# Optimization experiments

Measured on AMD Instinct MI355X. Metric: run time of the kernel, lower is better.

Reference implementation:

```python
"""Hybrid decoder layer: macaron SwiGLU pair around a gated parallel token-mixing block.

One layer computes
  x <- x + 1/2 * SwiGLU_1(RMSNorm(x))
  h  = RMSNorm(x)
  one combined projection h @ w_in -> [stick-breaking q,k,v | dilated q,k,v | memory-attn q | 3 branch gates]
  A: stick-breaking attention (6 heads, strictly causal, no softmax, no positions)
  B: LongNet dilated sliding-window softmax attention (3 groups x 2 heads with (w,d) = (128,1),(512,4),(2048,16)),
     QK-norm + shared T5 relative bias; the groups are combined per position by their softmax denominators
  C: cross-attention into 256 memory tokens (4 heads, QK-norm)
  each branch -> D_MODEL, merged by per-channel sigmoid gates from h, then one output projection
  x <- x + merged @ w_out
  x <- x + 1/2 * SwiGLU_2(RMSNorm(x))
Inputs: x (BATCH, SEQ, D_MODEL), mem (BATCH, 256, D_MODEL), weights. Output: (BATCH, SEQ, D_MODEL).
"""
import math
import jax
import jax.numpy as jnp
from jax import lax
import numpy as np

D_MODEL = 1024
BATCH = 4
SEQ = 8192
DEPTH = 1

HEAD_DIM = 64
N_SB_HEADS = 6
DIL_GROUPS = ((128, 1), (512, 4), (2048, 16))
HG = 2
N_DIL_HEADS = HG * len(DIL_GROUPS)
N_X_HEADS = 4
N_MEM = 256
D_FF = 2816
N_BUCKETS = 32
MAX_DISTANCE = 2048
Q_BLOCK = 128
EPS = 1e-6
N_BRANCH = 3
SB_W = N_SB_HEADS * HEAD_DIM
DIL_W = N_DIL_HEADS * HEAD_DIM
DIL_OUT_W = HG * HEAD_DIM
X_W = N_X_HEADS * HEAD_DIM
IN_COLS = 3 * SB_W + 3 * DIL_W + X_W + N_BRANCH * D_MODEL


def _rmsnorm(x, g):
    xf = x.astype(jnp.float32)
    y = xf * lax.rsqrt(jnp.mean(xf * xf, axis=-1, keepdims=True) + EPS)
    return (y * g.astype(jnp.float32)).astype(x.dtype)


def _swiglu(h, w_gu, w_down):
    a, b = jnp.split(h @ w_gu, 2, axis=-1)
    return (jax.nn.silu(a) * b) @ w_down


def _t5_bucket(dist):
    max_exact = N_BUCKETS // 2
    nf = jnp.maximum(dist, 1).astype(jnp.float32)
    large = max_exact + (jnp.log(nf / max_exact) / math.log(MAX_DISTANCE / max_exact)
                         * (N_BUCKETS - max_exact)).astype(jnp.int32)
    large = jnp.minimum(large, N_BUCKETS - 1)
    return jnp.where(dist < max_exact, dist, large)


def _stick_breaking(q, k, v):
    B, S, H, Dh = q.shape
    scale = 1.0 / math.sqrt(Dh)
    s_pos = jnp.arange(S, dtype=jnp.int32)

    def block(t0):
        qb = lax.dynamic_slice_in_dim(q, t0, Q_BLOCK, axis=1)
        z = jnp.einsum('bqhd,bkhd->bhqk', qb, k).astype(jnp.float32) * scale
        t = t0 + jnp.arange(Q_BLOCK, dtype=jnp.int32)
        causal = (s_pos[None, :] < t[:, None])[None, None]
        log_beta = jax.nn.log_sigmoid(z)
        log_keep = jnp.where(causal, jax.nn.log_sigmoid(-z), 0.0)
        after = lax.cumsum(log_keep, axis=3, reverse=True) - log_keep
        a = jnp.where(causal, jnp.exp(log_beta + after), 0.0)
        return jnp.einsum('bhqk,bkhd->bqhd', a.astype(v.dtype), v)

    starts = jnp.arange(S // Q_BLOCK, dtype=jnp.int32) * Q_BLOCK
    o = lax.map(block, starts)
    return o.transpose(1, 0, 2, 3, 4).reshape(B, S, H * Dh)


def _dilated_attention(q, k, v, rel_bias):
    B, S, _, Dh = q.shape
    qs = [q[:, :, g * HG:(g + 1) * HG] for g in range(len(DIL_GROUPS))]
    ks = [k[:, :, g * HG:(g + 1) * HG] for g in range(len(DIL_GROUPS))]
    vs = [v[:, :, g * HG:(g + 1) * HG] for g in range(len(DIL_GROUPS))]
    dists, biases = [], []
    for g, (w, d) in enumerate(DIL_GROUPS):
        dist = d * jnp.arange(w // d + 1, dtype=jnp.int32)
        dists.append(dist)
        tbl = rel_bias[:, g * HG:(g + 1) * HG].astype(jnp.float32)
        biases.append(tbl[_t5_bucket(dist)].T)

    def block(t0):
        t = t0 + jnp.arange(Q_BLOCK, dtype=jnp.int32)
        outs, lses = [], []
        for g in range(len(DIL_GROUPS)):
            qb = lax.dynamic_slice_in_dim(qs[g], t0, Q_BLOCK, axis=1)
            idx = t[:, None] - dists[g][None, :]
            valid = idx >= 0
            idx = jnp.maximum(idx, 0)
            kg = ks[g][:, idx]
            vg = vs[g][:, idx]
            logits = jnp.einsum('bqhd,bqkhd->bhqk', qb, kg).astype(jnp.float32)
            logits = logits + biases[g][None, :, None, :]
            logits = jnp.where(valid[None, None], logits, -jnp.inf)
            lse = jax.nn.logsumexp(logits, axis=-1)
            p = jnp.exp(logits - lse[..., None])
            outs.append(jnp.einsum('bhqk,bqkhd->bqhd', p.astype(vg.dtype), vg).astype(jnp.float32))
            lses.append(lse)
        wts = jax.nn.softmax(jnp.stack(lses, axis=0), axis=0)
        wts = wts.transpose(0, 1, 3, 2)[..., None]
        o = jnp.sum(wts * jnp.stack(outs, axis=0), axis=0)
        return o.astype(q.dtype).reshape(B, Q_BLOCK, HG * Dh)

    starts = jnp.arange(S // Q_BLOCK, dtype=jnp.int32) * Q_BLOCK
    o = lax.map(block, starts)
    return o.transpose(1, 0, 2, 3).reshape(B, S, HG * Dh)


def _memory_attention(q, mk, mv):
    B, S, H, Dh = q.shape
    logits = jnp.einsum('bshd,bmhd->bhsm', q, mk).astype(jnp.float32)
    p = jax.nn.softmax(logits, axis=-1)
    o = jnp.einsum('bhsm,bmhd->bshd', p.astype(mv.dtype), mv)
    return o.reshape(B, S, H * Dh)


def setup_inputs(seed: int = 0) -> dict:
    key = jax.random.key(seed)
    ks = jax.random.split(key, 24)
    f32 = jnp.float32

    def w(k, shape, fan_in, mult=1.0):
        return jax.random.normal(k, shape, f32) * (mult * fan_in ** -0.5)

    def gain(k, shape):
        return 1.0 + 0.05 * jax.random.normal(k, shape, f32)

    return {
        "x": jax.random.normal(ks[0], (BATCH, SEQ, D_MODEL), f32),
        "mem": jax.random.normal(ks[1], (BATCH, N_MEM, D_MODEL), f32),
        "rel_bias": 0.2 * jax.random.normal(ks[2], (N_BUCKETS, N_DIL_HEADS), f32),
        "ffn1_norm": gain(ks[3], (DEPTH, D_MODEL)),
        "ffn1_w_gu": w(ks[4], (DEPTH, D_MODEL, 2 * D_FF), D_MODEL),
        "ffn1_w_down": w(ks[5], (DEPTH, D_FF, D_MODEL), D_FF),
        "mix_norm": gain(ks[6], (DEPTH, D_MODEL)),
        "mem_norm": gain(ks[7], (DEPTH, D_MODEL)),
        "w_in": w(ks[8], (DEPTH, D_MODEL, IN_COLS), D_MODEL),
        "w_mem_kv": w(ks[9], (DEPTH, D_MODEL, 2 * X_W), D_MODEL),
        "dil_q_gain": gain(ks[10], (DEPTH, HEAD_DIM)),
        "dil_k_gain": gain(ks[11], (DEPTH, HEAD_DIM)),
        "x_q_gain": gain(ks[12], (DEPTH, HEAD_DIM)),
        "x_k_gain": gain(ks[13], (DEPTH, HEAD_DIM)),
        "w_br_sb": w(ks[14], (DEPTH, SB_W, D_MODEL), SB_W),
        "w_br_dil": w(ks[15], (DEPTH, DIL_OUT_W, D_MODEL), DIL_OUT_W),
        "w_br_x": w(ks[16], (DEPTH, X_W, D_MODEL), X_W),
        "w_out": w(ks[17], (DEPTH, D_MODEL, D_MODEL), D_MODEL),
        "ffn2_norm": gain(ks[18], (DEPTH, D_MODEL)),
        "ffn2_w_gu": w(ks[19], (DEPTH, D_MODEL, 2 * D_FF), D_MODEL),
        "ffn2_w_down": w(ks[20], (DEPTH, D_FF, D_MODEL), D_FF),
    }


def reference(x, mem, rel_bias, ffn1_norm, ffn1_w_gu, ffn1_w_down, mix_norm, mem_norm, w_in,
              w_mem_kv, dil_q_gain, dil_k_gain, x_q_gain, x_k_gain, w_br_sb, w_br_dil, w_br_x,
              w_out, ffn2_norm, ffn2_w_gu, ffn2_w_down):
    B, S, D = x.shape
    M = mem.shape[1]
    scale = 1.0 / math.sqrt(HEAD_DIM)
    split_at = [int(i) for i in np.cumsum([SB_W, SB_W, SB_W, DIL_W, DIL_W, DIL_W, X_W])]
    for l in range(DEPTH):
        x = x + 0.5 * _swiglu(_rmsnorm(x, ffn1_norm[l]), ffn1_w_gu[l], ffn1_w_down[l])

        h = _rmsnorm(x, mix_norm[l])
        proj = h @ w_in[l]
        q_sb, k_sb, v_sb, q_d, k_d, v_d, q_x, gates = jnp.split(proj, split_at, axis=-1)

        o_sb = _stick_breaking(q_sb.reshape(B, S, N_SB_HEADS, HEAD_DIM),
                               k_sb.reshape(B, S, N_SB_HEADS, HEAD_DIM),
                               v_sb.reshape(B, S, N_SB_HEADS, HEAD_DIM))

        qd = _rmsnorm(q_d.reshape(B, S, N_DIL_HEADS, HEAD_DIM), dil_q_gain[l]) * scale
        kd = _rmsnorm(k_d.reshape(B, S, N_DIL_HEADS, HEAD_DIM), dil_k_gain[l])
        o_dil = _dilated_attention(qd, kd, v_d.reshape(B, S, N_DIL_HEADS, HEAD_DIM), rel_bias)

        mn = _rmsnorm(mem, mem_norm[l])
        mk, mv = jnp.split(mn @ w_mem_kv[l], 2, axis=-1)
        mk = _rmsnorm(mk.reshape(B, M, N_X_HEADS, HEAD_DIM), x_k_gain[l])
        mv = mv.reshape(B, M, N_X_HEADS, HEAD_DIM)
        qx = _rmsnorm(q_x.reshape(B, S, N_X_HEADS, HEAD_DIM), x_q_gain[l]) * scale
        o_x = _memory_attention(qx, mk, mv)

        g = jax.nn.sigmoid(gates.astype(jnp.float32)).reshape(B, S, N_BRANCH, D).astype(x.dtype)
        merged = (g[:, :, 0] * (o_sb @ w_br_sb[l])
                  + g[:, :, 1] * (o_dil @ w_br_dil[l])
                  + g[:, :, 2] * (o_x @ w_br_x[l]))
        x = x + merged @ w_out[l]

        x = x + 0.5 * _swiglu(_rmsnorm(x, ffn2_norm[l]), ffn2_w_gu[l], ffn2_w_down[l])
    return x
```

## Files before the change

### kernel.hip

```cpp
#include <hip/hip_runtime.h>
#include <cstdint>
#include <cstdio>

constexpr int NB = 4, S = 8192, D = 1024, M = NB * S;
constexpr int FF = 2816, NGU = 2 * FF;
constexpr int HD = 64;
constexpr int NQKV = 2560, NGATE = 3072, INCOLS = NQKV + NGATE;
constexpr int QKVP = 2624;
constexpr int NMEM = 256, MROWS = NB * NMEM;
constexpr int NOC = 768;
constexpr float EPS = 1e-6f;
constexpr float LOG2E = 1.4426950408889634f;
constexpr float QSCALE = 0.125f * LOG2E;

typedef unsigned short bf16_t;
__device__ __forceinline__ float bf2f(bf16_t v) { return __uint_as_float(((unsigned)v) << 16); }
__device__ __forceinline__ bf16_t f2bf(float f) { unsigned u = __float_as_uint(f); return (bf16_t)((u + 0x7fffu + ((u >> 16) & 1u)) >> 16); }

constexpr size_t MiB = 1u << 20;
constexpr size_t WS_CTL = 0, CTL_ZERO_BYTES = 1 * MiB;
constexpr size_t WS_SS1 = 256 * 1024, WS_SS2 = 384 * 1024, WS_RSTD0 = 512 * 1024, WS_BIAS = 768 * 1024;
constexpr size_t WS_WGU1 = 2 * MiB, WS_WD1 = 13 * MiB, WS_WIN = 19 * MiB, WS_WGU2 = 30 * MiB, WS_WD2 = 41 * MiB, WS_WOUT = 47 * MiB, WS_WSB = 49 * MiB  , WS_WDIL = 51 * MiB, WS_WX = 52 * MiB, WS_WSB2 = 53 * MiB;
constexpr size_t WS_MK = 54 * MiB, WS_MVT = 55 * MiB;
constexpr size_t WS_XB = 64 * MiB;
constexpr size_t WS_BIG = 128 * MiB;
constexpr size_t WS_G = 296 * MiB;
constexpr size_t WS_END = 488 * MiB;
static_assert(WS_WGU1 + (size_t)NGU * D * 2 <= WS_WD1 && WS_WD1 + (size_t)D * FF * 2 <= WS_WIN && WS_WIN + (size_t)INCOLS * D * 2 <= WS_WGU2 && WS_WGU2 + (size_t)NGU * D * 2 <= WS_WD2 &&
              WS_WD2 + (size_t)D * FF * 2 <= WS_WOUT && WS_WOUT + (size_t)D * D * 2 <= WS_WSB && WS_XB + (size_t)M * D * 2 <= WS_BIG && WS_BIG + (size_t)M * QKVP * 2 <= WS_G && WS_G + (size_t)M * NGATE * 2 <= WS_END, "d_ws map");

__device__ const unsigned char T5B[3][129] = {
 {0,1,2,3,4,5,6,7,8,9,10,11,12,13,14,15,16,16,16,16,16,16,17,17,17,17,17,17,17,17,18,18,18,18,18,18,18,18,18,18,19,19,19,19,19,19,19,19,19,19,19,19,19,19,20,20,20,20,20,20,20,20,20,20,20,20,20,20,20,20,20,20,20,21,21,21,21,21,21,21,21,21,21,21,21,21,21,21,21,21,21,21,21,21,21,21,21,21,21,22,22,22,22,22,22,22,22,22,22,22,22,22,22,22,22,22,22,22,22,22,22,22,22,22,22,22,22,22,22},
 {0,4,8,12,16,16,17,17,18,18,19,19,19,19,20,20,20,20,20,21,21,21,21,21,21,22,22,22,22,22,22,22,22,22,23,23,23,23,23,23,23,23,23,23,23,23,24,24,24,24,24,24,24,24,24,24,24,24,24,24,24,24,25,25,25,25,25,25,25,25,25,25,25,25,25,25,25,25,25,25,25,25,25,26,26,26,26,26,26,26,26,26,26,26,26,26,26,26,26,26,26,26,26,26,26,26,26,26,26,26,26,26,26,27,27,27,27,27,27,27,27,27,27,27,27,27,27,27,27},
 {0,16,18,19,20,21,21,22,22,23,23,23,24,24,24,24,25,25,25,25,25,26,26,26,26,26,26,26,26,27,27,27,27,27,27,27,27,27,27,28,28,28,28,28,28,28,28,28,28,28,28,28,29,29,29,29,29,29,29,29,29,29,29,29,29,29,29,29,29,29,30,30,30,30,30,30,30,30,30,30,30,30,30,30,30,30,30,30,30,30,30,30,30,30,30,31,31,31,31,31,31,31,31,31,31,31,31,31,31,31,31,31,31,31,31,31,31,31,31,31,31,31,31,31,31,31,31,31,31}};

struct Ptrs {
    const float *x, *mem, *rel_bias, *ffn1_norm, *ffn1_w_gu, *ffn1_w_down, *mix_norm, *mem_norm, *w_in, *w_mem_kv,
                *dil_q_gain, *dil_k_gain, *x_q_gain, *x_k_gain, *w_br_sb, *w_br_dil, *w_br_x, *w_out, *ffn2_norm, *ffn2_w_gu, *ffn2_w_down;
    float* out; unsigned char* ws;
};

namespace nv {
__global__ void __launch_bounds__(256) rowprep(const float* x, bf16_t* XB, float* RSTD) {
    const int row = blockIdx.x * 4 + (threadIdx.x >> 6), lane = threadIdx.x & 63;
    const float* xr = x + (size_t)row * D; float s = 0.f;
    for (int c = lane; c < D; c += 64) { const float v = xr[c]; s += v * v; XB[(size_t)row * D + c] = f2bf(v); }
    for (int o = 1; o < 64; o <<= 1) s += __shfl_xor(s, o);
    if (lane == 0) RSTD[row] = 1.0f / sqrtf(s * (1.0f / D) + EPS);
}
__global__ void bias_tab(const float* rel_bias, float* BIAS) {
    const int i = threadIdx.x; if (i >= 129) return;
    for (int g = 0; g < 3; ++g) for (int hh = 0; hh < 2; ++hh) BIAS[(g * 2 + hh) * 129 + i] = rel_bias[T5B[g][i] * 6 + g * 2 + hh] * LOG2E;
}
__device__ __forceinline__ void tile_mm(float (&acc)[4][4], const bf16_t* A, int lda, const float* W, int ldw, int wcol, const float* gain, int K, int row0, float* sA, float* sB) {
    const int tid = threadIdx.x, ty = tid >> 4, tx = tid & 15;
    for (int k0 = 0; k0 < K; k0 += 16) {
        { const int r = tid >> 2, kk = (tid & 3) * 4; const bf16_t* ap = A + (size_t)(row0 + r) * lda + k0 + kk;
          for (int i = 0; i < 4; ++i) sA[(kk + i) * 65 + r] = bf2f(ap[i]); }
        { const int k = tid >> 4, n = (tid & 15) * 4; const float g = gain ? gain[k0 + k] : 1.0f; const float* wp = W + (size_t)(k0 + k) * ldw + wcol + n;
          for (int j = 0; j < 4; ++j) sB[k * 64 + n + j] = wp[j] * g; }
        __syncthreads();
#pragma unroll
        for (int k = 0; k < 16; ++k) { float a[4], b[4];
#pragma unroll
            for (int i = 0; i < 4; ++i) a[i] = sA[k * 65 + ty * 4 + i];
#pragma unroll
            for (int j = 0; j < 4; ++j) b[j] = sB[k * 64 + tx * 4 + j];
#pragma unroll
            for (int i = 0; i < 4; ++i)
#pragma unroll
                for (int j = 0; j < 4; ++j) acc[i][j] += a[i] * b[j]; }
        __syncthreads();
    }
}
#define NV_TILE_DECL __shared__ float sA[16 * 65]; __shared__ float sB[16 * 64]; const int tid = threadIdx.x, ty = tid >> 4, tx = tid & 15; const int row0 = blockIdx.y * 64, col0 = blockIdx.x * 64;
#define NV_ZERO(a) for (int i = 0; i < 4; ++i) for (int j = 0; j < 4; ++j) a[i][j] = 0.f;

__global__ void __launch_bounds__(256) ffn_up(const bf16_t* A, const float* W, const float* gain, const float* RSTD, const float* SS, bf16_t* H) {
    NV_TILE_DECL; float a[4][4], b[4][4]; NV_ZERO(a); NV_ZERO(b);
    tile_mm(a, A, D, W, NGU, col0, gain, D, row0, sA, sB);
    tile_mm(b, A, D, W, NGU, FF + col0, gain, D, row0, sA, sB);
    for (int i = 0; i < 4; ++i) { const int row = row0 + ty * 4 + i; const float r = RSTD ? RSTD[row] : 1.0f / sqrtf(SS[row] * (1.0f / D) + EPS);
        for (int j = 0; j < 4; ++j) { const float av = a[i][j] * r, bv = b[i][j] * r; const float h = av / (1.0f + __expf(-av)) * bv; H[(size_t)row * FF + col0 + tx * 4 + j] = f2bf(h); } }
}
__global__ void __launch_bounds__(256) gemm_res(const bf16_t* A, int lda, int K, const float* W, const float* res, float alpha, float* out, bf16_t* XB, float* SS) {
    NV_TILE_DECL; float a[4][4]; NV_ZERO(a);
    tile_mm(a, A, lda, W, D, col0, nullptr, K, row0, sA, sB);
    for (int i = 0; i < 4; ++i) { const int row = row0 + ty * 4 + i; float s = 0.f;
        for (int j = 0; j < 4; ++j) { const size_t o = (size_t)row * D + col0 + tx * 4 + j; const float v = res[o] + alpha * a[i][j]; out[o] = v; if (XB) XB[o] = f2bf(v); s += v * v; }
        if (SS) { s += __shfl_xor(s, 1); s += __shfl_xor(s, 2); s += __shfl_xor(s, 4); s += __shfl_xor(s, 8); if (tx == 0) atomicAdd(SS + row, s); } }
}
__global__ void __launch_bounds__(256) win(const bf16_t* A, const float* W, const float* gain, const float* SS, const float* gq, const float* gk, const float* gxq, bf16_t* QKV, bf16_t* G) {
    NV_TILE_DECL; float a[4][4]; NV_ZERO(a);
    tile_mm(a, A, D, W, INCOLS, col0, gain, D, row0, sA, sB);
    const int head = col0 / 64;
    for (int i = 0; i < 4; ++i) { const int row = row0 + ty * 4 + i; const float r = 1.0f / sqrtf(SS[row] * (1.0f / D) + EPS); float s = 0.f;
        for (int j = 0; j < 4; ++j) { a[i][j] *= r; s += a[i][j] * a[i][j]; }
        s += __shfl_xor(s, 1); s += __shfl_xor(s, 2); s += __shfl_xor(s, 4); s += __shfl_xor(s, 8);
        const float hr = 1.0f / sqrtf(s * (1.0f / HD) + EPS);
        for (int j = 0; j < 4; ++j) { const int d = tx * 4 + j; float v = a[i][j];
            if (head >= 40) { G[(size_t)row * NGATE + (col0 - NQKV) + d] = f2bf(1.0f / (1.0f + __expf(-v))); continue; }
            if (head < 6) v *= QSCALE;
            else if (head >= 18 && head < 24) v = v * hr * gq[d] * QSCALE;
            else if (head >= 24 && head < 30) v = v * hr * gk[d];
            else if (head >= 36) v = v * hr * gxq[d] * QSCALE;
            QKV[(size_t)row * NQKV + col0 + d] = f2bf(v); } }
}
__global__ void __launch_bounds__(512) memkv(const float* mem, const float* gmem, const float* W, const float* gxk, bf16_t* MK, bf16_t* MVT) {
    __shared__ float sx[D]; __shared__ float red[8];
    const int row = blockIdx.x, tid = threadIdx.x, lane = tid & 63, w = tid >> 6; float s = 0.f;
    for (int c = tid; c < D; c += 512) { const float v = mem[(size_t)row * D + c]; s += v * v; sx[c] = v * gmem[c]; }
    for (int o = 1; o < 64; o <<= 1) s += __shfl_xor(s, o);
    if (lane == 0) red[w] = s; __syncthreads();
    float tot = 0.f; for (int i = 0; i < 8; ++i) tot += red[i];
    const float r = 1.0f / sqrtf(tot * (1.0f / D) + EPS);
    float acc = 0.f; for (int k = 0; k < D; ++k) acc += sx[k] * W[(size_t)k * 512 + tid];
    acc *= r;
    const int b = row / NMEM, m = row % NMEM, head = w & 3, d = lane;
    if (w < 4) { float q = acc * acc; for (int o = 1; o < 64; o <<= 1) q += __shfl_xor(q, o);
        MK[(size_t)row * 256 + head * 64 + d] = f2bf(acc / sqrtf(q * (1.0f / HD) + EPS) * gxk[d]); }
    else MVT[((size_t)(b * 4 + head) * 64 + d) * NMEM + m] = f2bf(acc);
}
__device__ __forceinline__ void load_row64(float (&v)[64], const bf16_t* p) {
    const uint4* p4 = (const uint4*)p;
#pragma unroll
    for (int i = 0; i < 8; ++i) { const uint4 u = p4[i]; const unsigned w[4] = {u.x, u.y, u.z, u.w};
#pragma unroll
        for (int j = 0; j < 4; ++j) { v[i * 8 + j * 2] = __uint_as_float(w[j] << 16); v[i * 8 + j * 2 + 1] = __uint_as_float(w[j] & 0xffff0000u); } }
}
__global__ void __launch_bounds__(64) sb_attn(const bf16_t* QKV, bf16_t* OC) {
    const int t = blockIdx.x * 64 + threadIdx.x, h = blockIdx.y, b = blockIdx.z;
    float q[64], o[64]; load_row64(q, QKV + (size_t)(b * S + t) * NQKV + h * 64);
#pragma unroll
    for (int d = 0; d < 64; ++d) o[d] = 0.f;
    float after = 0.f;
    for (int s = blockIdx.x * 64 + 62; s >= 0; --s) {
        const bf16_t* kp = QKV + (size_t)(b * S + s) * NQKV + 384 + h * 64; const bf16_t* vp = kp + 384;
        float kv[64]; load_row64(kv, kp); float z = 0.f;
#pragma unroll
        for (int d = 0; d < 64; ++d) z += q[d] * kv[d];
        const float e = exp2f(-fabsf(z)), l2 = log2f(1.0f + e), sp = fmaxf(z, 0.f) + l2, lb = z - sp;
        const bool on = s < t; const float a = on ? exp2f(lb + after) : 0.f; if (on) after -= sp;
        load_row64(kv, vp);
#pragma unroll
        for (int d = 0; d < 64; ++d) o[d] += a * kv[d];
    }
    bf16_t* op = OC + (size_t)(b * S + t) * NOC + h * 64;
#pragma unroll
    for (int d = 0; d < 64; ++d) op[d] = f2bf(o[d]);
}
__global__ void __launch_bounds__(64) dil_attn(const bf16_t* QKV, const float* BIAS, bf16_t* OC) {
    const int t = blockIdx.x * 64 + threadIdx.x, hh = blockIdx.y, b = blockIdx.z;
    float o[64];
#pragma unroll
    for (int d = 0; d < 64; ++d) o[d] = 0.f;
    float mx = -1e30f, Z = 0.f;
    for (int g = 0; g < 3; ++g) { const int dl = g == 0 ? 1 : (g == 1 ? 4 : 16); const int head = g * 2 + hh;
        float q[64]; load_row64(q, QKV + (size_t)(b * S + t) * NQKV + 1152 + head * 64);
        for (int i = 0; i <= 128; ++i) { const int pos = t - dl * i; if (pos < 0) break;
            const bf16_t* kp = QKV + (size_t)(b * S + pos) * NQKV + 1536 + head * 64; float kv[64]; load_row64(kv, kp); float z = 0.f;
#pragma unroll
            for (int d = 0; d < 64; ++d) z += q[d] * kv[d];
            z += BIAS[(g * 2 + hh) * 129 + i];
            const float mn = fmaxf(mx, z), al = exp2f(mx - mn), p = exp2f(z - mn); mx = mn; Z = Z * al + p;
            load_row64(kv, kp + 384);
#pragma unroll
            for (int d = 0; d < 64; ++d) o[d] = o[d] * al + p * kv[d]; } }
    const float rz = 1.0f / Z; bf16_t* op = OC + (size_t)(b * S + t) * NOC + 384 + hh * 64;
#pragma unroll
    for (int d = 0; d < 64; ++d) op[d] = f2bf(o[d] * rz);
}
__global__ void __launch_bounds__(64) mem_attn(const bf16_t* QKV, const bf16_t* MK, const bf16_t* MVT, bf16_t* OC) {
    const int t = blockIdx.x * 64 + threadIdx.x, head = blockIdx.y, b = blockIdx.z;
    float q[64], o[64]; load_row64(q, QKV + (size_t)(b * S + t) * NQKV + 2304 + head * 64);
#pragma unroll
    for (int d = 0; d < 64; ++d) o[d] = 0.f;
    float mx = -1e30f, Z = 0.f;
    for (int m = 0; m < NMEM; ++m) { float kv[64]; load_row64(kv, MK + (size_t)(b * NMEM + m) * 256 + head * 64); float z = 0.f;
#pragma unroll
        for (int d = 0; d < 64; ++d) z += q[d] * kv[d];
        const float mn = fmaxf(mx, z), al = exp2f(mx - mn), p = exp2f(z - mn); mx = mn; Z = Z * al + p;
#pragma unroll
        for (int d = 0; d < 64; ++d) o[d] = o[d] * al + p * bf2f(MVT[((size_t)(b * 4 + head) * 64 + d) * NMEM + m]); }
    const float rz = 1.0f / Z; bf16_t* op = OC + (size_t)(b * S + t) * NOC + 512 + head * 64;
#pragma unroll
    for (int d = 0; d < 64; ++d) op[d] = f2bf(o[d] * rz);
}
__global__ void __launch_bounds__(256) merge(const bf16_t* OC, const float* Wsb, const float* Wdil, const float* Wx, bf16_t* G) {
    NV_TILE_DECL; float a0[4][4], a1[4][4], a2[4][4]; NV_ZERO(a0); NV_ZERO(a1); NV_ZERO(a2);
    tile_mm(a0, OC, NOC, Wsb, D, col0, nullptr, 384, row0, sA, sB);
    tile_mm(a1, OC + 384, NOC, Wdil, D, col0, nullptr, 128, row0, sA, sB);
    tile_mm(a2, OC + 512, NOC, Wx, D, col0, nullptr, 256, row0, sA, sB);
    for (int i = 0; i < 4; ++i) { const int row = row0 + ty * 4 + i;
        for (int j = 0; j < 4; ++j) { bf16_t* gp = G + (size_t)row * NGATE + col0 + tx * 4 + j;
            const float v = bf2f(gp[0]) * a0[i][j] + bf2f(gp[D]) * a1[i][j] + bf2f(gp[2 * D]) * a2[i][j]; gp[0] = f2bf(v); } }
}
}

namespace pg8 {
#define PG8_LAS __attribute__((address_space(3)))
typedef short bf16x8 __attribute__((ext_vector_type(8)));
typedef float f32x4 __attribute__((ext_vector_type(4)));
typedef float f32x2 __attribute__((ext_vector_type(2)));
typedef unsigned u32x4 __attribute__((ext_vector_type(4)));
typedef unsigned u32x2 __attribute__((ext_vector_type(2)));
constexpr int BM = 256, BK = 64, HALF = 128, HTB = HALF * BK * 2  , STAGE_BYTES = 8 * HTB, NXCD = 8, WGM = 8;

__host__ __device__ __forceinline__ int lds_byte(int r, int c) { const int st = (r >> 4) * 2 + (c >> 5), rr = r & 15, cc = c & 31, ob = rr * 64 + cc * 2; return st * 1024 + (ob ^ (((ob >> 9) & 1) << 5)); }
__host__ __device__ __forceinline__ void stage_rc(int b, int& R, int& C) { const int st = b / 1024, sb = b % 1024, swz = sb ^ (((sb >> 9) & 1) << 5); R = (st >> 1) * 16 + swz / 64; C = (st & 1) * 32 + (swz % 64) / 2; }
__host__ __device__ __forceinline__ int perm32(int rho) { const int n = rho >> 4, i = rho & 15; return 8 * (i >> 2) + 4 * n + (i & 3); }

struct Unit { int pm, pn; };
struct Gemm { const bf16_t* A; const bf16_t* Bt; int M, N, K, lda; };

struct StaticOrder {
    int nM, nN, nwg, G, c;
    __host__ __device__ void init(int M_, int N_, int G_, int c_) { nM = M_ / BM; nN = N_ / BM; nwg = nM * nN; G = G_; c = c_; }
    __host__ __device__ bool next(int i, Unit& u) const {
        const long L = (long)i * G + c; if (L >= nwg) return false;
        int wgid = (int)L; { const int q = nwg / NXCD, r = nwg % NXCD, xcd = wgid % NXCD, off = wgid / NXCD; wgid = (xcd < r ? xcd * (q + 1) : r * (q + 1) + (xcd - r) * q) + off; }
        const int nig = WGM * nN, gid = wgid / nig, fm = gid * WGM, gsz = (nM - fm) < WGM ? (nM - fm) : WGM;
        u.pm = fm + ((wgid % nig) % gsz); u.pn = (wgid % nig) / gsz; return true;
    }
};

typedef float f32x2_t __attribute__((ext_vector_type(2))); typedef __bf16 bf16x2_t __attribute__((ext_vector_type(2)));
__device__ __forceinline__ unsigned cvt_pk_bf16(float lo, float hi) { const f32x2_t v = {lo, hi}; return __builtin_bit_cast(unsigned, __builtin_convertvector(v, bf16x2_t)); }
__device__ __forceinline__ float fast_sigmoid(float v) { return __builtin_amdgcn_rcpf(1.0f + __builtin_amdgcn_exp2f(-LOG2E * v)); }
__device__ __forceinline__ float row_rstd(const float* rstd, const float* ss, int row) { return rstd ? rstd[row] : __builtin_amdgcn_rsqf(ss[row] * (1.0f / D) + EPS); }

struct EpiFfnUp {
    static constexpr bool PERM = true, FOLD = false, EPI_TWICE = false, EPI_DRY = false; static constexpr int TOUCH = 0;
    bf16_t* H; const float* rstd; const float* ss;
    __device__ __forceinline__ void operator()(const f32x4 (&acc)[2][2][4][2], const Unit& u, int wr, int wc, int fr, int fq) const {
        const int row0 = u.pm * BM + wr * 64 + fr, col0 = u.pn * 128 + wc * 32 + 8 * fq;
#pragma unroll
        for (int ai = 0; ai < 2; ++ai)
#pragma unroll
            for (int m = 0; m < 4; ++m) { const int row = row0 + ai * HALF + m * 16; const float r = row_rstd(rstd, ss, row); float h[8];
#pragma unroll
                for (int n = 0; n < 2; ++n)
#pragma unroll
                    for (int i = 0; i < 4; ++i) { const float a = acc[ai][0][m][n][i] * r, b = acc[ai][1][m][n][i] * r; h[n * 4 + i] = a * fast_sigmoid(a) * b; }
                u32x4 w; w.x = cvt_pk_bf16(h[0], h[1]); w.y = cvt_pk_bf16(h[2], h[3]); w.z = cvt_pk_bf16(h[4], h[5]); w.w = cvt_pk_bf16(h[6], h[7]);
                *(u32x4*)(H + (size_t)row * FF + col0) = w; }
    }
};
template <bool RES_BF16, bool OUT_F32, bool OUT_BF16> struct EpiRes {
    static constexpr bool PERM = false, FOLD = false, EPI_TWICE = false, EPI_DRY = false;
    static constexpr int TOUCH = 0;
    const float* resf; const bf16_t* resb; float* out; bf16_t* xb; float* ss; float alpha;
    __device__ __forceinline__ void touch(const Unit& u, int k, int wid, int lane, PG8_LAS unsigned char* lds) const {
        const int L = wid * (RES_BF16 ? 128 : 256) + k * 64 + lane, row = RES_BF16 ? (L >> 2) : (L >> 3), seg = RES_BF16 ? (L & 3) : (L & 7);
        const char* src = RES_BF16 ? (const char*)(resb + (size_t)(u.pm * BM + row) * D + u.pn * BM + seg * 64) : (const char*)(resf + (size_t)(u.pm * BM + row) * D + u.pn * BM + seg * 32);
        __builtin_amdgcn_global_load_lds((const unsigned*)src, (PG8_LAS unsigned*)(lds + 131072 + 2048 + wid * 256), 4, 0, 0);
    }
    __device__ __forceinline__ void operator()(const f32x4 (&acc)[2][2][4][2], const Unit& u, int wr, int wc, int fr, int fq) const {
        const int row0 = u.pm * BM + wr * 64 + fr, col0 = u.pn * BM + wc * 32 + 4 * fq;
#pragma unroll
        for (int ai = 0; ai < 2; ++ai) {
            f32x4 rvf[RES_BF16 ? 1 : 4][2][2]; u32x2 rvb[RES_BF16 ? 4 : 1][2][2];
#pragma unroll
            for (int m = 0; m < 4; ++m) { const size_t off = (size_t)(row0 + ai * HALF + m * 16) * D + col0;
#pragma unroll
                for (int bj = 0; bj < 2; ++bj)
#pragma unroll
                    for (int n = 0; n < 2; ++n) { if (RES_BF16) rvb[m][bj][n] = *(const u32x2*)(resb + off + bj * HALF + n * 16); else rvf[m][bj][n] = *(const f32x4*)(resf + off + bj * HALF + n * 16); } }
            asm volatile("" ::: "memory");
#pragma unroll
            for (int m = 0; m < 4; ++m) { const int row = row0 + ai * HALF + m * 16; const size_t off = (size_t)row * D + col0; float s = 0.f;
#pragma unroll
                for (int bj = 0; bj < 2; ++bj)
#pragma unroll
                    for (int n = 0; n < 2; ++n) {
                        f32x4 rv;
                        if (RES_BF16) { const u32x2 w = rvb[m][bj][n]; rv = (f32x4){__uint_as_float(w.x << 16), __uint_as_float(w.x & 0xffff0000u), __uint_as_float(w.y << 16), __uint_as_float(w.y & 0xffff0000u)}; }
                        else rv = rvf[m][bj][n];
                        const f32x4 o = rv + acc[ai][bj][m][n] * alpha;
                        if (OUT_F32) *(f32x4*)(out + off + bj * HALF + n * 16) = o;
                        s += (o[0] * o[0] + o[1] * o[1]) + (o[2] * o[2] + o[3] * o[3]);
                        if (OUT_BF16) { u32x2 w; w.x = cvt_pk_bf16(o[0], o[1]); w.y = cvt_pk_bf16(o[2], o[3]); *(u32x2*)(xb + off + bj * HALF + n * 16) = w; } }
                if (ss) { s += __shfl_xor(s, 16); s += __shfl_xor(s, 32); if (fq == 0) atomicAdd(ss + row, s); } }
            asm volatile("" ::: "memory"); }
    }
};
struct EpiWin {
    static constexpr bool PERM = true, FOLD = false, EPI_TWICE = false, EPI_DRY = false; static constexpr int TOUCH = 0;
    bf16_t* QKV; bf16_t* G; const float* ss1; const float *gq, *gk, *gxq; bf16_t* dry; bf16_t* drybase;
    __device__ __forceinline__ void operator()(const f32x4 (&acc)[2][2][4][2], const Unit& u, int wr, int wc, int fr, int fq) const {
        const int row0 = u.pm * BM + wr * 64 + fr;
        if (u.pn >= 10) {
            const int col0 = (u.pn - 10) * BM + wc * 64 + 8 * fq;
#pragma unroll
            for (int ai = 0; ai < 2; ++ai)
#pragma unroll
                for (int m = 0; m < 4; ++m) { const int row = row0 + ai * HALF + m * 16; const float r = row_rstd(nullptr, ss1, row);
#pragma unroll
                    for (int bj = 0; bj < 2; ++bj) { const f32x4 v0 = acc[ai][bj][m][0] * r, v1 = acc[ai][bj][m][1] * r; u32x4 w;
                        w.x = cvt_pk_bf16(v0[0], v0[1]); w.y = cvt_pk_bf16(v0[2], v0[3]); w.z = cvt_pk_bf16(v1[0], v1[1]); w.w = cvt_pk_bf16(v1[2], v1[3]);
                        *(u32x4*)(dry ? dry + ((fr + 16 * fq) * 8) : G + (size_t)row * NGATE + col0 + bj * 32) = w; } }
            return;
        }
        const int head = 4 * u.pn + wc;
        const bool norm = (head >= 18 && head < 30) || head >= 36;
        const float* gain = (head >= 18 && head < 24) ? gq : (head >= 24 && head < 30) ? gk : (head >= 36) ? gxq : nullptr;
        const float cs = (head < 6 || (head >= 18 && head < 24) || head >= 36) ? QSCALE : 1.0f;
        f32x4 mul[2][2];
#pragma unroll
        for (int bj = 0; bj < 2; ++bj)
#pragma unroll
            for (int n = 0; n < 2; ++n) { f32x4 g = {1.f, 1.f, 1.f, 1.f}; if (gain) g = *(const f32x4*)(gain + 32 * bj + 8 * fq + 4 * n); mul[bj][n] = g * cs; }
#pragma unroll
        for (int ai = 0; ai < 2; ++ai)
#pragma unroll
            for (int m = 0; m < 4; ++m) { const int row = row0 + ai * HALF + m * 16; const float r = row_rstd(nullptr, ss1, row); f32x4 v[2][2]; float s = 0.f;
#pragma unroll
                for (int bj = 0; bj < 2; ++bj)
#pragma unroll
                    for (int n = 0; n < 2; ++n) { v[bj][n] = acc[ai][bj][m][n] * r; const f32x4 t = v[bj][n]; s += (t[0] * t[0] + t[1] * t[1]) + (t[2] * t[2] + t[3] * t[3]); }
                float hr = 1.0f;
                if (norm) { s += __shfl_xor(s, 16); s += __shfl_xor(s, 32); hr = __builtin_amdgcn_rsqf(s * (1.0f / HD) + EPS); }
#pragma unroll
                for (int bj = 0; bj < 2; ++bj) { const f32x4 v0 = v[bj][0] * mul[bj][0] * hr, v1 = v[bj][1] * mul[bj][1] * hr; u32x4 w;
                    w.x = cvt_pk_bf16(v0[0], v0[1]); w.y = cvt_pk_bf16(v0[2], v0[3]); w.z = cvt_pk_bf16(v1[0], v1[1]); w.w = cvt_pk_bf16(v1[2], v1[3]);
                    *(u32x4*)(dry ? dry + ((fr + 16 * fq) * 8) : QKV + (size_t)row * QKVP + head * 64 + bj * 32 + 8 * fq) = w; } }
    }
};
template <int STEP> struct EpiBranch {
    static constexpr bool PERM = false, FOLD = false, EPI_TWICE = false, EPI_DRY = false; static constexpr int TOUCH = 0;
    bf16_t* G; bf16_t* macc;
    static __device__ __forceinline__ f32x4 up4(u32x2 w) { return (f32x4){__uint_as_float(w.x << 16), __uint_as_float(w.x & 0xffff0000u), __uint_as_float(w.y << 16), __uint_as_float(w.y & 0xffff0000u)}; }
    __device__ __forceinline__ void operator()(const f32x4 (&acc)[2][2][4][2], const Unit& u, int wr, int wc, int fr, int fq) const {
        const int row0 = u.pm * BM + wr * 64 + fr, col0 = u.pn * BM + wc * 32 + 4 * fq;
#pragma unroll
        for (int ai = 0; ai < 2; ++ai) {
            u32x2 gw[4][2][2], mw[STEP > 0 ? 4 : 1][2][2];
#pragma unroll
            for (int m = 0; m < 4; ++m) { const int row = row0 + ai * HALF + m * 16;
#pragma unroll
                for (int bj = 0; bj < 2; ++bj)
#pragma unroll
                    for (int n = 0; n < 2; ++n) { const int col = col0 + bj * HALF + n * 16; gw[m][bj][n] = *(const u32x2*)(G + (size_t)row * NGATE + col + STEP * D);
                        if (STEP > 0) mw[m][bj][n] = *(const u32x2*)(macc + (size_t)row * D + col); } }
            asm volatile("" ::: "memory");
#pragma unroll
            for (int m = 0; m < 4; ++m) { const int row = row0 + ai * HALF + m * 16;
#pragma unroll
                for (int bj = 0; bj < 2; ++bj)
#pragma unroll
                    for (int n = 0; n < 2; ++n) { const int col = col0 + bj * HALF + n * 16;
                        f32x4 g = up4(gw[m][bj][n]);
#pragma unroll
                        for (int i = 0; i < 4; ++i) g[i] = fast_sigmoid(g[i]);
                        f32x4 v = g * acc[ai][bj][m][n];
                        if (STEP > 0) v += up4(mw[m][bj][n]);
                        u32x2 w; w.x = cvt_pk_bf16(v[0], v[1]); w.y = cvt_pk_bf16(v[2], v[3]);
                        if (STEP < 2) *(u32x2*)(macc + (size_t)row * D + col) = w; else *(u32x2*)(G + (size_t)row * NGATE + col) = w; } }
            asm volatile("" ::: "memory"); }
    }
};
struct EpiMerge {
    static constexpr bool PERM = false, FOLD = true, EPI_TWICE = false, EPI_DRY = false; static constexpr int TOUCH = 0;
    static constexpr int F1 = 6, F2 = 8, NT = 12;
    bf16_t* G;
    static __device__ __forceinline__ f32x4 ldg(const bf16_t* p) { const u32x2 w = *(const u32x2*)p;
        f32x4 g = {__uint_as_float(w.x << 16), __uint_as_float(w.x & 0xffff0000u), __uint_as_float(w.y << 16), __uint_as_float(w.y & 0xffff0000u)};
#pragma unroll
        for (int i = 0; i < 4; ++i) g[i] = fmaxf(g[i], 1e-20f);
        return g; }
    __device__ __forceinline__ void fold(f32x4 (&acc)[2][2][4][2], const Unit& u, int step, int wr, int wc, int fr, int fq) const {
        int ln; asm volatile("v_mbcnt_lo_u32_b32 %0, -1, 0\n\tv_mbcnt_hi_u32_b32 %0, -1, %0" : "=v"(ln));
        const int row0 = u.pm * BM + wr * 64 + (ln & 15), col0 = u.pn * BM + wc * 32 + 4 * (ln >> 4);
#pragma unroll
        for (int ai = 0; ai < 2; ++ai)
#pragma unroll
            for (int m = 0; m < 4; ++m) { const bf16_t* gp = G + (unsigned)((row0 + ai * HALF + m * 16) * NGATE + col0 + step * D);
#pragma unroll
                for (int bj = 0; bj < 2; ++bj)
#pragma unroll
                    for (int n = 0; n < 2; ++n) { const f32x4 ga = ldg(gp + bj * HALF + n * 16), gb = ldg(gp + D + bj * HALF + n * 16); f32x4 r;
#pragma unroll
                        for (int i = 0; i < 4; ++i) r[i] = ga[i] * __builtin_amdgcn_rcpf(gb[i]);
                        acc[ai][bj][m][n] *= r; }
                asm volatile("" ::: "memory"); }
    }
    __device__ __forceinline__ void operator()(const f32x4 (&acc)[2][2][4][2], const Unit& u, int wr, int wc, int fr, int fq) const {
        int ln; asm volatile("v_mbcnt_lo_u32_b32 %0, -1, 0\n\tv_mbcnt_hi_u32_b32 %0, -1, %0" : "=v"(ln));
        const int row0 = u.pm * BM + wr * 64 + (ln & 15), col0 = u.pn * BM + wc * 32 + 4 * (ln >> 4);
#pragma unroll
        for (int ai = 0; ai < 2; ++ai)
#pragma unroll
            for (int m = 0; m < 4; ++m) { bf16_t* gp = G + (unsigned)((row0 + ai * HALF + m * 16) * NGATE + col0);
#pragma unroll
                for (int bj = 0; bj < 2; ++bj)
#pragma unroll
                    for (int n = 0; n < 2; ++n) { const f32x4 v = acc[ai][bj][m][n] * ldg(gp + 2 * D + bj * HALF + n * 16);
                        u32x2 w; w.x = cvt_pk_bf16(v[0], v[1]); w.y = cvt_pk_bf16(v[2], v[3]); *(u32x2*)(gp + bj * HALF + n * 16) = w; }
                asm volatile("" ::: "memory"); }
    }
};

template <class Epi, class Sched>
__device__ __forceinline__ void gemm_phase(PG8_LAS unsigned char* lds, const Gemm g, const Sched& S, const Epi& E, const int wid  ) {
    int lane; asm volatile("v_mbcnt_lo_u32_b32 %0, -1, 0\n\tv_mbcnt_hi_u32_b32 %0, -1, %0" : "=v"(lane));
    const int tid = wid * 64 + lane, wr = wid >> 2, wc = wid & 3, fr = lane & 15, fq = lane >> 4;
    const int K = g.K, nt = K / BK, lda = g.lda;
    unsigned voffA[2], voffB[2];
#pragma unroll
    for (int i = 0; i < 2; ++i) { int R, C; stage_rc(tid * 16 + i * 8192, R, C); const int Rb = Epi::PERM ? ((R & ~31) + perm32(R & 31)) : R;
        voffA[i] = (unsigned)(R * lda + C) * 2u; voffB[i] = (unsigned)(Rb * K + C) * 2u; }
    const size_t kstep = (size_t)(BK * 2);
    const size_t hsA = (size_t)HALF * lda * 2, hsB = (size_t)HALF * K * 2;
    const size_t tsA = 2 * hsA, tsB = 2 * hsB;
    const unsigned ldsw = (unsigned)wid * 1024u;
    const int aoff = lds_byte(wr * 64 + fr, fq * 8), boff = lds_byte(wc * 32 + fr, fq * 8);
#define PG8_SA(b, h) (((b) * 2 + (h)) * HTB)
#define PG8_SB(b, h) ((4 + (b) * 2 + (h)) * HTB)
#define PG8_STAGE(bufoff, gbase, voff) do { _Pragma("unroll") for (int _i = 0; _i < 2; ++_i) \
        __builtin_amdgcn_global_load_lds((const unsigned*)((const char*)(gbase) + (voff)[_i]), (PG8_LAS unsigned*)(lds + (bufoff) + ldsw + _i * 8192), 16, 0, 0); } while (0)
    PG8_LAS const unsigned char* ldsA = lds + aoff; PG8_LAS const unsigned char* ldsB = lds + 4 * HTB + boff;
    asm volatile("" : "+v"(ldsA), "+v"(ldsB));
#define PG8_LDA(dst, b, h) do { _Pragma("unroll") for (int m = 0; m < 4; ++m) _Pragma("unroll") for (int k = 0; k < 2; ++k) dst[m][k] = *(const PG8_LAS bf16x8*)(ldsA + ((b) * 2 + (h)) * HTB + m * 2048 + k * 1024); } while (0)
#define PG8_LDB(dst, b, h) do { _Pragma("unroll") for (int n = 0; n < 2; ++n) _Pragma("unroll") for (int k = 0; k < 2; ++k) dst[n][k] = *(const PG8_LAS bf16x8*)(ldsB + ((b) * 2 + (h)) * HTB + n * 2048 + k * 1024); } while (0)
#define PG8_MMA(ai, bj, At, Bt) do { __builtin_amdgcn_s_setprio(1); _Pragma("unroll") for (int m = 0; m < 4; ++m) _Pragma("unroll") for (int n = 0; n < 2; ++n) _Pragma("unroll") for (int k = 0; k < 2; ++k) \
        acc[ai][bj][m][n] = __builtin_amdgcn_mfma_f32_16x16x32_bf16(Bt[n][k], At[m][k], acc[ai][bj][m][n], 0, 0, 0); __builtin_amdgcn_s_setprio(0); } while (0)
#define PG8_WAIT_V(n) asm volatile("s_waitcnt vmcnt(" #n ")" ::: "memory")
#define PG8_WAIT_L(n) asm volatile("s_waitcnt lgkmcnt(" #n ")" ::: "memory")
#define PG8_BAR __builtin_amdgcn_s_barrier()
#define PG8_SCHED __builtin_amdgcn_sched_barrier(0)
#define PG8_KTILE2(t) do { \
            const bool last = (t == nt - 2); \
            const char* a1 = cA + (size_t)(t + 1) * kstep; \
            const char* a2 = last ? nA : cA + (size_t)(t + 2) * kstep; const char* b2 = last ? nB : cB + (size_t)(t + 2) * kstep; \
            const char* a3 = a2 + kstep; const char* b3 = b2 + kstep; \
            PG8_LDB(B0, 0, 0); PG8_LDB(B1, 0, 1); PG8_SCHED; PG8_LDA(At, 0, 0); PG8_STAGE(PG8_SA(1, 1), a1 + hsA, voffA); \
            PG8_WAIT_V(8); PG8_WAIT_L(0); PG8_BAR; PG8_MMA(0, 0, At, B0); PG8_MMA(0, 1, At, B1); PG8_BAR; PG8_SCHED; \
            PG8_LDA(At, 0, 1); PG8_STAGE(PG8_SB(0, 0), b2, voffB); PG8_STAGE(PG8_SB(0, 1), b2 + hsB, voffB); PG8_STAGE(PG8_SA(0, 0), a2, voffA); \
            PG8_WAIT_V(8); PG8_WAIT_L(0); PG8_BAR; PG8_MMA(1, 0, At, B0); PG8_MMA(1, 1, At, B1); PG8_BAR; PG8_SCHED; \
            PG8_LDB(B0, 1, 0); PG8_LDB(B1, 1, 1); PG8_SCHED; PG8_LDA(At, 1, 0); PG8_STAGE(PG8_SA(0, 1), a2 + hsA, voffA); \
            PG8_WAIT_V(8); PG8_WAIT_L(0); PG8_BAR; PG8_MMA(0, 0, At, B0); PG8_MMA(0, 1, At, B1); PG8_BAR; PG8_SCHED; \
            PG8_LDA(At, 1, 1); PG8_STAGE(PG8_SB(1, 0), b3, voffB); PG8_STAGE(PG8_SB(1, 1), b3 + hsB, voffB); PG8_STAGE(PG8_SA(1, 0), a3, voffA); \
            PG8_WAIT_V(8); PG8_WAIT_L(0); PG8_BAR; PG8_MMA(1, 0, At, B0); PG8_MMA(1, 1, At, B1); PG8_BAR; PG8_SCHED; \
        } while (0)
    Unit cur, nxt; int ui = 0;
    if (!S.next(0, cur)) return;
    f32x4 acc[2][2][4][2];
#pragma unroll
    for (int a = 0; a < 2; ++a)
#pragma unroll
        for (int b = 0; b < 2; ++b)
#pragma unroll
            for (int m = 0; m < 4; ++m)
#pragma unroll
                for (int n = 0; n < 2; ++n) acc[a][b][m][n] = (f32x4){0.f, 0.f, 0.f, 0.f};
    bf16x8 At[4][2], B0[2][2], B1[2][2];
    const char* cA = (const char*)g.A + (size_t)cur.pm * tsA; const char* cB = (const char*)g.Bt + (size_t)cur.pn * tsB;
    PG8_STAGE(PG8_SB(0, 0), cB, voffB); PG8_STAGE(PG8_SB(0, 1), cB + hsB, voffB); PG8_STAGE(PG8_SA(0, 0), cA, voffA); PG8_STAGE(PG8_SA(0, 1), cA + hsA, voffA);
    if (wr == 1) PG8_BAR;
    PG8_WAIT_V(2); PG8_BAR;
    PG8_STAGE(PG8_SB(1, 0), cB + kstep, voffB); PG8_STAGE(PG8_SA(1, 0), cA + kstep, voffA); PG8_STAGE(PG8_SB(1, 1), cB + hsB + kstep, voffB);
    PG8_WAIT_V(6); PG8_BAR;
    for (;;) {
        const bool has_next = S.next(ui + 1, nxt);
        const char* nA = has_next ? (const char*)g.A + (size_t)nxt.pm * tsA : cA; const char* nB = has_next ? (const char*)g.Bt + (size_t)nxt.pn * tsB : cB;
        if constexpr (Epi::FOLD) {
            static_assert(Epi::NT == 12 && Epi::F1 == 6 && Epi::F2 == 8, "the fold walk below is written out for K = 384 | 128 | 256");
            PG8_KTILE2(0); PG8_KTILE2(2); PG8_KTILE2(4);
            PG8_SCHED; E.fold(acc, cur, 0, wr, wc, fr, fq); PG8_SCHED;
            PG8_KTILE2(6);
            PG8_SCHED; E.fold(acc, cur, 1, wr, wc, fr, fq); PG8_SCHED;
            PG8_KTILE2(8); PG8_KTILE2(10);
        } else {
            for (int t = 0; t < nt; t += 2) { if constexpr (Epi::TOUCH > 0) { if (t < 2 * Epi::TOUCH) E.touch(cur, t >> 1, wid, lane, lds); } PG8_KTILE2(t); }
        }
        if (wr == 0) PG8_BAR;
        E(acc, cur, wr, wc, fr, fq);
        if constexpr (Epi::EPI_TWICE) { asm volatile("" ::: "memory"); E(acc, cur, wr, wc, fr, fq); }
        if constexpr (Epi::EPI_DRY) { asm volatile("" ::: "memory"); Epi E2 = E; E2.dry = E.drybase + (size_t)(blockIdx.x * 8 + wid) * 512; E2(acc, cur, wr, wc, fr, fq); }
        if (!has_next) break;
#pragma unroll
        for (int a = 0; a < 2; ++a)
#pragma unroll
            for (int b = 0; b < 2; ++b)
#pragma unroll
                for (int m = 0; m < 4; ++m)
#pragma unroll
                    for (int n = 0; n < 2; ++n) acc[a][b][m][n] = (f32x4){0.f, 0.f, 0.f, 0.f};
        cur = nxt; cA = nA; cB = nB; ++ui;
        if (wr == 1) PG8_BAR;
    }
    PG8_WAIT_V(0);
    PG8_BAR;
#undef PG8_SA
#undef PG8_SB
#undef PG8_STAGE
#undef PG8_LDA
#undef PG8_LDB
#undef PG8_MMA
#undef PG8_WAIT_V
#undef PG8_WAIT_L
#undef PG8_BAR
#undef PG8_SCHED
#undef PG8_KTILE2
}
}

namespace att {
#define ATT_LAS __attribute__((address_space(3)))
typedef short bf16x8 __attribute__((ext_vector_type(8)));
typedef short s16x4 __attribute__((ext_vector_type(4)));
typedef float f32x16 __attribute__((ext_vector_type(16)));
typedef unsigned u32x2 __attribute__((ext_vector_type(2)));
typedef unsigned u32x4 __attribute__((ext_vector_type(4)));
constexpr int KSTRIDE = 144, KSTAGE = 32 * KSTRIDE;
constexpr int VSTRIDE = 192, VSTAGE = 32 * VSTRIDE;
constexpr int WSTAGE = KSTAGE + VSTAGE;
constexpr int TBLN = 132;
constexpr int LDS_TBL = 0, LDS_VST = 4096, LDS_BYTES = LDS_VST + 8 * WSTAGE;
constexpr float NEG = -1e30f;
__device__ __forceinline__ int crow(int r, int hi) { return (r & 3) + 8 * (r >> 2) + 4 * hi; }
typedef float f32x2_t __attribute__((ext_vector_type(2))); typedef __bf16 bf16x2_t __attribute__((ext_vector_type(2)));
__device__ __forceinline__ unsigned cvtpk(float lo, float hi) { const f32x2_t v = {lo, hi}; return __builtin_bit_cast(unsigned, __builtin_convertvector(v, bf16x2_t)); }

__device__ __forceinline__ void load_frag4(bf16x8 (&f)[4], const bf16_t* rowp, int hi) {
#pragma unroll
    for (int d0 = 0; d0 < 4; ++d0) f[d0] = *(const bf16x8*)(rowp + d0 * 16 + hi * 8);
}
__device__ __forceinline__ f32x16 qk_tile(const bf16x8 (&kf)[4], const bf16x8 (&qf)[4]) {
    f32x16 s = {0.f, 0.f, 0.f, 0.f, 0.f, 0.f, 0.f, 0.f, 0.f, 0.f, 0.f, 0.f, 0.f, 0.f, 0.f, 0.f};
#pragma unroll
    for (int d0 = 0; d0 < 4; ++d0) s = __builtin_amdgcn_mfma_f32_32x32x16_bf16(kf[d0], qf[d0], s, 0, 0, 0);
    return s;
}
struct TileRegs { u32x4 k[4], v[4]; };
template <class KRow, class VRow> __device__ __forceinline__ void load_tile(TileRegs& t, KRow krow, VRow vrow, int lane) {
#pragma unroll
    for (int j = 0; j < 4; ++j) { const int r = 8 * j + (lane >> 3); t.k[j] = *(const u32x4*)(krow(r) + (lane & 7) * 8); t.v[j] = *(const u32x4*)(vrow(r) + (lane & 7) * 8); }
}
__device__ __forceinline__ void stage_tile(ATT_LAS unsigned char* st, const TileRegs& t, int lane) {
#pragma unroll
    for (int j = 0; j < 4; ++j) { const int r = 8 * j + (lane >> 3);
        *(ATT_LAS u32x4*)(st + r * KSTRIDE + (lane & 7) * 16) = t.k[j]; *(ATT_LAS u32x4*)(st + KSTAGE + r * VSTRIDE + (lane & 7) * 16) = t.v[j]; }
}
__device__ __forceinline__ void read_kfrag(bf16x8 (&kf)[4], ATT_LAS const unsigned char* st, int lane) {
    ATT_LAS const unsigned char* p = st + (lane & 31) * KSTRIDE + (lane >> 5) * 16;
#pragma unroll
    for (int d0 = 0; d0 < 4; ++d0) kf[d0] = *(ATT_LAS const bf16x8*)(p + d0 * 32);
}
typedef short v4i16_t __attribute__((ext_vector_type(4)));
__device__ __forceinline__ s16x4 vtr(ATT_LAS const unsigned char* p) { return __builtin_bit_cast(s16x4, __builtin_amdgcn_ds_read_tr16_b64_v4i16((ATT_LAS v4i16_t*)p)); }
__device__ __forceinline__ void read_vfrag(bf16x8 (&vf)[2][2], ATT_LAS const unsigned char* vb) {
#pragma unroll
    for (int s = 0; s < 2; ++s)
#pragma unroll
        for (int d0 = 0; d0 < 2; ++d0) { const s16x4 lo = vtr(vb + (16 * s) * VSTRIDE + 64 * d0), hi = vtr(vb + (16 * s + 8) * VSTRIDE + 64 * d0);
            vf[s][d0] = (bf16x8){lo[0], lo[1], lo[2], lo[3], hi[0], hi[1], hi[2], hi[3]}; }
}
__device__ __forceinline__ void pv_mma(f32x16 (&o)[2], const bf16x8 (&vf)[2][2], const bf16x8 (&pw)[2]) {
#pragma unroll
    for (int s = 0; s < 2; ++s)
#pragma unroll
        for (int d0 = 0; d0 < 2; ++d0) o[d0] = __builtin_amdgcn_mfma_f32_32x32x16_bf16(vf[s][d0], pw[s], o[d0], 0, 0, 0);
}
__device__ __forceinline__ float swap32(float x) { const auto rr = __builtin_amdgcn_permlane32_swap(__float_as_uint(x), __float_as_uint(x), false, false); return __uint_as_float((__builtin_amdgcn_mbcnt_hi(~0u, __builtin_amdgcn_mbcnt_lo(~0u, 0u)) < 32u) ? rr[1] : rr[0]); }
__device__ __forceinline__ void pack_p(bf16x8 (&pw)[2], const f32x16& p) {
#pragma unroll
    for (int s = 0; s < 2; ++s) { u32x4 w; w.x = cvtpk(p[8 * s], p[8 * s + 1]); w.y = cvtpk(p[8 * s + 2], p[8 * s + 3]); w.z = cvtpk(p[8 * s + 4], p[8 * s + 5]); w.w = cvtpk(p[8 * s + 6], p[8 * s + 7]);
        pw[s] = __builtin_bit_cast(bf16x8, w); }
}
__device__ __forceinline__ void softmax_step(f32x16& p, float& m, float& zl, f32x16 (&o)[2]) {
    float tm = fmaxf(fmaxf(p[0], p[1]), fmaxf(p[2], p[3]));
#pragma unroll
    for (int r = 4; r < 16; r += 4) tm = fmaxf(tm, fmaxf(fmaxf(p[r], p[r + 1]), fmaxf(p[r + 2], p[r + 3])));
    { const auto rr = __builtin_amdgcn_permlane32_swap(__float_as_uint(tm), __float_as_uint(tm), false, false); tm = fmaxf(__uint_as_float(rr[0]), __uint_as_float(rr[1])); }
    const float mn = fmaxf(m, tm), al = __builtin_amdgcn_exp2f(m - mn); m = mn;
    float s = 0.f;
#pragma unroll
    for (int r = 0; r < 16; ++r) { p[r] = __builtin_amdgcn_exp2f(p[r] - mn); s += p[r]; }
    zl = zl * al + s;
#pragma unroll
    for (int d0 = 0; d0 < 2; ++d0)
#pragma unroll
        for (int r = 0; r < 16; ++r) o[d0][r] *= al;
}
__device__ __forceinline__ void store_o(const f32x16 (&o)[2], float scale, bf16_t* orow, int hi) {
#pragma unroll
    for (int d0 = 0; d0 < 2; ++d0)
#pragma unroll
        for (int g = 0; g < 4; ++g) { u32x2 w; w.x = cvtpk(o[d0][4 * g] * scale, o[d0][4 * g + 1] * scale); w.y = cvtpk(o[d0][4 * g + 2] * scale, o[d0][4 * g + 3] * scale);
            *(u32x2*)(orow + 32 * d0 + 8 * g + 4 * hi) = w; }
}

template <bool DRY = false> __device__ __forceinline__ void sb_unit(int id, const bf16_t* QKV, bf16_t* OC, ATT_LAS unsigned char* vst, int lane) {
    asm volatile("" : "+v"(lane));
    const int bh = id >> 8, qt = id & 255, b = bh / 6, h = bh - 6 * b, t0 = qt * 32, i = lane & 31, hi = lane >> 5;
    const bf16_t* base = QKV + (size_t)b * S * QKVP + h * 64;
    bf16x8 qf[4]; load_frag4(qf, base + (size_t)(t0 + i) * QKVP, hi);
    f32x16 o[2];
#pragma unroll
    for (int r = 0; r < 16; ++r) { o[0][r] = 0.f; o[1][r] = 0.f; }
    ATT_LAS const unsigned char* vb = vst + KSTAGE + (4 * hi + ((lane & 15) >> 2)) * VSTRIDE + ((lane >> 4) & 1) * 32 + (lane & 3) * 8;
    float c = 0.f;
#define SB_LOAD(T_, k_) load_tile(T_, [&](int r) { return base + 384 + (size_t)((k_) + r) * QKVP; }, [&](int r) { return base + 768 + (size_t)((k_) + r) * QKVP; }, lane)
    auto tile = [&](const int k0, TileRegs& tr, const int knext) __attribute__((always_inline)) -> bool {
        asm volatile("s_waitcnt lgkmcnt(0)" ::: "memory");
        stage_tile(vst, tr, lane);
        if (knext >= 0 && !DRY) SB_LOAD(tr, knext);
        asm volatile("s_waitcnt lgkmcnt(0)" ::: "memory");
        bf16x8 kf[4], vf[2][2]; read_kfrag(kf, vst, lane); read_vfrag(vf, vb);
        f32x16 z = qk_tile(kf, qf);
        float w[16];
        const bool diag = (k0 == t0);
#pragma unroll
        for (int r = 0; r < 16; ++r) { const float zz = z[r], e = __builtin_amdgcn_exp2f(-fabsf(zz)), l2 = __builtin_amdgcn_logf(1.0f + e);
            w[r] = fmaxf(zz, 0.f) + l2; z[r] = fminf(zz, 0.f) - l2; }
        if (diag) { int ii = i - 4 * hi; asm volatile("" : "+v"(ii));
#pragma unroll
            for (int r = 0; r < 16; ++r) if (!((r & 3) + 8 * (r >> 2) < ii)) { w[r] = 0.f; z[r] = NEG; } }
        float a[16], T[4], Tp[4];
#pragma unroll
        for (int g = 0; g < 4; ++g) { a[4 * g + 3] = 0.f; a[4 * g + 2] = w[4 * g + 3]; a[4 * g + 1] = a[4 * g + 2] + w[4 * g + 2]; a[4 * g] = a[4 * g + 1] + w[4 * g + 1]; T[g] = a[4 * g] + w[4 * g]; }
#pragma unroll
        for (int g = 0; g < 4; ++g) { const auto rr = __builtin_amdgcn_permlane32_swap(__float_as_uint(T[g]), __float_as_uint(T[g]), false, false); Tp[g] = __uint_as_float(hi == 0 ? rr[1] : rr[0]); }
        const float p3 = T[3] + Tp[3], p2 = T[2] + Tp[2], p1 = T[1] + Tp[1], p0 = T[0] + Tp[0];
        float cum[4]; cum[3] = 0.f; cum[2] = p3; cum[1] = p3 + p2; cum[0] = cum[1] + p1; const float total = cum[0] + p0;
        f32x16 p;
#pragma unroll
        for (int g = 0; g < 4; ++g) { const float bg = c - cum[g] - (hi == 0 ? Tp[g] : 0.f);
#pragma unroll
            for (int j = 0; j < 4; ++j) p[4 * g + j] = __builtin_amdgcn_exp2f(z[4 * g + j] + (bg - a[4 * g + j])); }
        c -= total;
        bf16x8 pw[2]; pack_p(pw, p);
        pv_mma(o, vf, pw);
        return k0 < 32 || __all(c < -150.0f);
    };
    TileRegs ta, tb;
    SB_LOAD(ta, t0); if (t0 >= 32) SB_LOAD(tb, t0 - 32);
#pragma unroll 1
    for (int k0 = t0; ; k0 -= 64) {
        if (tile(k0, ta, k0 - 64)) break;
        if (tile(k0 - 32, tb, k0 - 96)) break;
    }
#undef SB_LOAD
    store_o(o, 1.0f, OC + (size_t)(DRY ? ((b * S + t0 + i) & 4095) : (b * S + t0 + i)) * NOC + h * 64, hi);
}

__device__ __forceinline__ void dil_tile(int T, int& g, int& kt) { if (T < 5) { g = 2; kt = T; } else if (T < 13) { g = 1; kt = T - 5; } else { g = 0; kt = T - 13; } }
__device__ __forceinline__ void dil_unit(int id, const bf16_t* QKV, bf16_t* OC, ATT_LAS const float* tbl, ATT_LAS unsigned char* vst, int lane) {
    asm volatile("" : "+v"(lane));
    const int b = id >> 9, hh = (id >> 8) & 1, blk = (id >> 4) & 15, res = id & 15, i = lane & 31, hi = lane >> 5;
    const int tb = 512 * blk + res, tq = tb + 16 * i;
    const bf16_t* base = QKV + (size_t)b * S * QKVP;
    f32x16 o[2];
#pragma unroll
    for (int r = 0; r < 16; ++r) { o[0][r] = 0.f; o[1][r] = 0.f; }
    ATT_LAS const unsigned char* vb = vst + KSTAGE + (4 * hi + ((lane & 15) >> 2)) * VSTRIDE + ((lane >> 4) & 1) * 32 + (lane & 3) * 8;
    float m = NEG, zl = 0.f;
    bf16x8 qf[4];
#define DIL_LOAD(R_, T_) do { int g_, kt_; dil_tile((T_), g_, kt_); const int sh_ = 2 * g_, hd_ = 2 * g_ + hh, rg_ = tb & ((1 << sh_) - 1), Jt_ = (tb >> sh_) - 128 + 32 * kt_, Jm_ = (S >> sh_) - 1; \
        auto krow_ = [&](int r) { int J_ = Jt_ + r; J_ = J_ < 0 ? 0 : J_; J_ = J_ > Jm_ ? Jm_ : J_; return base + (size_t)(rg_ + (J_ << sh_)) * QKVP + 1536 + hd_ * 64; }; \
        load_tile(R_, krow_, [&](int r) { return krow_(r) + 384; }, lane); } while (0)
    int gprev = -1;
    auto tile = [&](const int T, TileRegs& tr) __attribute__((always_inline)) {
        int g, kt; dil_tile(T, g, kt);
        const int sh = 2 * g, sq = 16 >> sh, Jt0 = (tb >> sh) - 128 + 32 * kt;
        if (g != gprev) { load_frag4(qf, base + (size_t)tq * QKVP + 1152 + (2 * g + hh) * 64, hi); gprev = g; }
        const bool skip = Jt0 + 31 < 0;
        asm volatile("s_waitcnt lgkmcnt(0)" ::: "memory");
        if (!skip) stage_tile(vst, tr, lane);
        if (T + 2 < 33) DIL_LOAD(tr, T + 2);
        if (skip) return;
        ATT_LAS const float* tb_g = tbl + (g * 2 + hh) * TBLN + 1;
        asm volatile("s_waitcnt lgkmcnt(0)" ::: "memory");
        bf16x8 kf[4], vf[2][2]; read_kfrag(kf, vst, lane); read_vfrag(vf, vb);
        f32x16 p = qk_tile(kf, qf);
        const int c0 = sq * i + 128 - 32 * kt - 4 * hi;
#pragma unroll
        for (int r = 0; r < 16; ++r) { const int kk = (r & 3) + 8 * (r >> 2); int idx = c0 - kk; idx = idx < -1 ? -1 : idx; idx = idx > 129 ? 129 : idx;
            float bv = tb_g[idx]; if (Jt0 + 4 * hi + kk < 0) bv = NEG; p[r] += bv; }
        softmax_step(p, m, zl, o);
        bf16x8 pw[2]; pack_p(pw, p);
        pv_mma(o, vf, pw);
    };
    TileRegs ta, tbq;
    DIL_LOAD(ta, 0); DIL_LOAD(tbq, 1);
#pragma unroll 1
    for (int T = 0; T < 33; T += 2) {
        tile(T, ta);
        if (T + 1 < 33) tile(T + 1, tbq);
    }
#undef DIL_LOAD
    float Z; { const auto rr = __builtin_amdgcn_permlane32_swap(__float_as_uint(zl), __float_as_uint(zl), false, false); Z = __uint_as_float(rr[0]) + __uint_as_float(rr[1]); }
    store_o(o, 1.0f / Z, OC + (size_t)(b * S + tq) * NOC + 384 + hh * 64, hi);
}

__device__ __forceinline__ void mem_unit(int id, const bf16_t* QKV, const bf16_t* MK, const bf16_t* MV, bf16_t* OC, ATT_LAS unsigned char* vst, int lane) {
    asm volatile("" : "+v"(lane));
    const int b = id >> 10, head = (id >> 8) & 3, qt = id & 255, t0 = qt * 32, i = lane & 31, hi = lane >> 5;
    bf16x8 qf[4]; load_frag4(qf, QKV + (size_t)(b * S + t0 + i) * QKVP + 2304 + head * 64, hi);
    f32x16 o[2];
#pragma unroll
    for (int r = 0; r < 16; ++r) { o[0][r] = 0.f; o[1][r] = 0.f; }
    ATT_LAS const unsigned char* vb = vst + KSTAGE + (4 * hi + ((lane & 15) >> 2)) * VSTRIDE + ((lane >> 4) & 1) * 32 + (lane & 3) * 8;
    float m = NEG, zl = 0.f;
    const bf16_t* kb = MK + (size_t)(b * NMEM) * 256 + head * 64; const bf16_t* vbs = MV + (size_t)(b * NMEM) * 256 + head * 64;
    TileRegs tn;
    load_tile(tn, [&](int r) { return kb + (size_t)r * 256; }, [&](int r) { return vbs + (size_t)r * 256; }, lane);
#pragma unroll 1
    for (int kt = 0; kt < 8; ++kt) {
        const TileRegs tc = tn;
        if (kt + 1 < 8) { const int mn = 32 * (kt + 1); load_tile(tn, [&](int r) { return kb + (size_t)(mn + r) * 256; }, [&](int r) { return vbs + (size_t)(mn + r) * 256; }, lane); }
        asm volatile("s_waitcnt lgkmcnt(0)" ::: "memory");
        stage_tile(vst, tc, lane);
        asm volatile("s_waitcnt lgkmcnt(0)" ::: "memory");
        bf16x8 kf[4], vf[2][2]; read_kfrag(kf, vst, lane); read_vfrag(vf, vb);
        f32x16 p = qk_tile(kf, qf);
        softmax_step(p, m, zl, o);
        bf16x8 pw[2]; pack_p(pw, p);
        pv_mma(o, vf, pw);
    }
    float Z; { const auto rr = __builtin_amdgcn_permlane32_swap(__float_as_uint(zl), __float_as_uint(zl), false, false); Z = __uint_as_float(rr[0]) + __uint_as_float(rr[1]); }
    store_o(o, 1.0f / Z, OC + (size_t)(b * S + t0 + i) * NOC + 512 + head * 64, hi);
}
}

constexpr int RING_OFF = 0, RING_BYTES = 131072;
constexpr int LDSCTL_OFF = RING_BYTES, MISC_OFF = LDSCTL_OFF + 320;
constexpr int LDS_BYTES = 147456;
static_assert(att::LDS_BYTES <= RING_BYTES && pg8::STAGE_BYTES <= RING_BYTES && MISC_OFF + 128 <= LDS_BYTES, "LDS map");
#define GAS __attribute__((address_space(1)))
#define LAS __attribute__((address_space(3)))
typedef unsigned v4u __attribute__((ext_vector_type(4)));
typedef float f32x4 __attribute__((ext_vector_type(4)));
typedef GAS unsigned gu32;
#define LDS_WAIT() asm volatile("s_waitcnt lgkmcnt(0)" ::: "memory")
constexpr int CW_BAR = 4096;
#define XB_TMO      128
#define XB_XCNT(j)  (256  + 64 * (j))
#define XB_XSUB(j)  (1280 + 64 * (j))
#define XB_XGEN(j)  (2304 + 64 * (j))
#define XB_TOP      3328
#define XB_TOPGEN   3392
#define XCD_BAR_WORDS 3456
#define XB_SPIN_CAP (1u << 18)

__device__ __forceinline__ unsigned xb_ld(unsigned* p)              { return __hip_atomic_load(p, __ATOMIC_RELAXED, __HIP_MEMORY_SCOPE_AGENT); }
__device__ __forceinline__ unsigned xb_add(unsigned* p, unsigned v) { return __hip_atomic_fetch_add(p, v, __ATOMIC_RELAXED, __HIP_MEMORY_SCOPE_AGENT); }
__device__ __forceinline__ unsigned xb_xcc_id() { return (unsigned)__builtin_amdgcn_s_getreg((3 << 11) | 20) & 0xFu; }
#define XB_SPIN(cond, bar) do { unsigned _sp = 0; while (cond) { __builtin_amdgcn_s_sleep(1); \
    if ((++_sp & 255u) == 0u) { if (xb_ld(&(bar)[XB_TMO])) break; if (_sp > XB_SPIN_CAP) { atomicAdd(&(bar)[XB_TMO], 1u); break; } } } } while (0)

struct XcdBarrier {
    int wave; unsigned* bar; unsigned x;
    volatile LAS unsigned* st;
};

__device__ __forceinline__ bool xb_thread0(int wave) { int ln; asm volatile("v_mbcnt_lo_u32_b32 %0, -1, 0\n\tv_mbcnt_hi_u32_b32 %0, -1, %0" : "=v"(ln)); return ln == 0 && wave == 0; }
__device__ __forceinline__ XcdBarrier xcd_barrier_post(unsigned* bar, volatile LAS unsigned* st, int wave) {
    XcdBarrier b; b.wave = wave; b.bar = bar; b.x = xb_xcc_id(); b.st = st;
    if (xb_thread0(wave)) (void)xb_add(&bar[XB_XCNT(b.x)], 1u);
    return b;
}
__device__ __forceinline__ void xcd_barrier_complete(unsigned* bar, unsigned x, unsigned& nloc, unsigned& nx) {
    const unsigned G = gridDim.x * gridDim.y * gridDim.z;
    unsigned sum, cnt, mine, sp = 0u;
    for (;;) {
        sum = 0u; cnt = 0u; mine = 0u;
#pragma unroll
        for (unsigned j = 0; j < 16; ++j) { const unsigned c = xb_ld(&bar[XB_XCNT(j)]); sum += c; cnt += (c > 0u) ? 1u : 0u; mine = (j == x) ? c : mine; }
        if (sum == G) break;
        __builtin_amdgcn_s_sleep(1);
        if ((++sp & 255u) == 0u) { if (xb_ld(&bar[XB_TMO])) break; if (sp > XB_SPIN_CAP) { atomicAdd(&bar[XB_TMO], 1u); break; } }
    }
    nloc = mine > 0u ? mine : 1u; nx = cnt > 0u ? cnt : 1u;
}

__device__ __forceinline__ void xcd_barrier(const XcdBarrier& b) {
    asm volatile("s_waitcnt vmcnt(0)" ::: "memory");
    __syncthreads();
    if (xb_thread0(b.wave)) {
        unsigned* bar = b.bar;
        __builtin_amdgcn_s_waitcnt(0);
        unsigned nloc = b.st[0], nx = b.st[1];
        if (nloc == 0u) { xcd_barrier_complete(bar, b.x, nloc, nx); b.st[0] = nloc; b.st[1] = nx; }
        const unsigned old = xb_add(&bar[XB_XSUB(b.x)], 1u);
        const unsigned gen = old / nloc;
        if (old + 1u == (gen + 1u) * nloc) {
            __builtin_amdgcn_fence(__ATOMIC_RELEASE, "agent");
            asm volatile("s_waitcnt vmcnt(0)" ::: "memory");
            const unsigned og = xb_add(&bar[XB_TOP], 1u);
            const unsigned tg = og / nx;
            if (og + 1u == (tg + 1u) * nx) xb_add(&bar[XB_TOPGEN], 1u);
            else XB_SPIN(xb_ld(&bar[XB_TOPGEN]) == tg, bar);
            __builtin_amdgcn_fence(__ATOMIC_ACQUIRE, "agent");
            xb_add(&bar[XB_XGEN(b.x)], 1u);
            asm volatile("s_waitcnt vmcnt(0)" ::: "memory");
        } else {
            XB_SPIN(xb_ld(&bar[XB_XGEN(b.x)]) == gen, bar);
            __builtin_amdgcn_fence(__ATOMIC_ACQUIRE, "agent");
            asm volatile("s_waitcnt vmcnt(0)" ::: "memory");
        }
    }
    __syncthreads();

}

struct Frame {
    LAS unsigned char* lds;
    volatile LAS unsigned* MISC;
    gu32* ctl;
    int wave, vcu, G;
};
__device__ __forceinline__ int lane_now() { int ln; asm volatile("v_mbcnt_lo_u32_b32 %0, -1, 0\n\tv_mbcnt_hi_u32_b32 %0, -1, %0" : "=v"(ln)); return ln; }

__device__ __forceinline__ unsigned pk2(float lo, float hi) { return (unsigned)f2bf(lo) | ((unsigned)f2bf(hi) << 16); }
__device__ __forceinline__ int dest_row(int kind, int n0) {
    if (kind == 1) return n0 < FF ? (n0 >> 7) * 256 + (n0 & 127) : ((n0 - FF) >> 7) * 256 + 128 + ((n0 - FF) & 127);
    if (kind == 2) return (n0 & ~255) + (((n0 >> 5) & 1) << 7) + (((n0 >> 6) & 3) << 5);
    return n0;
}
__device__ __forceinline__ void p0_item_load(float (&v)[32], const float* W, const float* gain, int N, int item, int lane) {
    const int nblk = N / 32, kb = item / nblk, nb = item % nblk, k0 = 64 * kb, n0 = 32 * nb;
#pragma unroll
    for (int i = 0; i < 32; ++i) { const int kk = 2 * i + (lane >> 5); const float g = gain ? gain[k0 + kk] : 1.0f; v[i] = W[(size_t)(k0 + kk) * N + n0 + (lane & 31)] * g; }
}
__device__ __forceinline__ void p0_item_finish(const float (&v)[32], int N, bf16_t* WT, int kind, int ldk, int koff, LAS float* scr, int item, int lane) {
    const int nblk = N / 32, kb = item / nblk, nb = item % nblk, k0 = 64 * kb, n0 = 32 * nb;
#pragma unroll
    for (int i = 0; i < 32; ++i) scr[(2 * i + (lane >> 5)) * 33 + (lane & 31)] = v[i];
    LDS_WAIT(); asm volatile("" ::: "memory");
    const int c = lane & 7, r0 = dest_row(kind, n0);
#pragma unroll
    for (int j = 0; j < 4; ++j) { const int n = (lane >> 3) + 8 * j; const LAS float* s = scr + (8 * c) * 33 + n;
        v4u o; o.x = pk2(s[0 * 33], s[1 * 33]); o.y = pk2(s[2 * 33], s[3 * 33]); o.z = pk2(s[4 * 33], s[5 * 33]); o.w = pk2(s[6 * 33], s[7 * 33]);
        *(GAS v4u*)(WT + (size_t)(r0 + n) * ldk + koff + k0 + 8 * c) = o; }
    LDS_WAIT(); asm volatile("" ::: "memory");
}
__device__ __forceinline__ float wave_sum(float v) {
#pragma unroll
    for (int o = 1; o < 64; o <<= 1) v += __shfl_xor(v, o);
    return v;
}
__device__ __forceinline__ void p0_row(const float* xrow, bf16_t* orow, float* rstd, int lane) {
    const GAS f32x4* xr = (const GAS f32x4*)xrow + lane;
    f32x4 v[4]; float s = 0.f;
#pragma unroll
    for (int j = 0; j < 4; ++j) { v[j] = xr[64 * j]; s += (v[j].x * v[j].x + v[j].y * v[j].y) + (v[j].z * v[j].z + v[j].w * v[j].w); }
    s = wave_sum(s);
    GAS unsigned long long* o8 = (GAS unsigned long long*)orow + lane;
#pragma unroll
    for (int j = 0; j < 4; ++j) o8[64 * j] = (unsigned long long)pk2(v[j].x, v[j].y) | ((unsigned long long)pk2(v[j].z, v[j].w) << 32);
    if (lane == 0) *rstd = 1.0f / sqrtf(s * (1.0f / D) + EPS);
}
#ifndef USE_FOLD
#define USE_FOLD 0
#endif
#ifndef P4_REP_DIL
#define P4_REP_DIL 0
#endif
#ifndef P4_REP_MEM
#define P4_REP_MEM 0
#endif
#ifndef P4_REP_SB
#define P4_REP_SB 0
#endif
#ifndef P5_REP
#define P5_REP 0
#endif
#ifndef P0_REP_T
#define P0_REP_T 0
#endif
#ifndef P0_REP_R
#define P0_REP_R 0
#endif
struct WItem { const float* W; const float* gain; bf16_t* WT; int K, N, kind, ldk, koff; };
__device__ __forceinline__ void p0_prologue(Frame& F, const Ptrs& P) {
    unsigned char* ws = P.ws; const int lane_ = lane_now(), tid_ = F.wave * 64 + lane_;
    for (int u = F.vcu; u < 256; u += F.G) {
        const int rg = u >> 3, hd = u & 7, head = hd & 3, r0 = rg * 32, kb = 128 * F.wave;
        LAS float* sx = (LAS float*)(F.lds + F.wave * 16384);
        LAS float* part = (LAS float*)(F.lds + F.wave * 16384);
        const f32x4 gn = ((const GAS f32x4*)(P.mem_norm + kb))[lane_ & 31];
        float sq[16];
#pragma unroll
        for (int j = 0; j < 16; ++j) { const int r = 2 * j + (lane_ >> 5); const f32x4 v = ((const GAS f32x4*)(P.mem + (size_t)(r0 + r) * D + kb))[lane_ & 31];
            sq[j] = (v.x * v.x + v.y * v.y) + (v.z * v.z + v.w * v.w); *(LAS f32x4*)(sx + r * 128 + 4 * (lane_ & 31)) = v * gn; }
#pragma unroll
        for (int j = 0; j < 16; ++j) { float s = sq[j]; s += __shfl_xor(s, 1); s += __shfl_xor(s, 2); s += __shfl_xor(s, 4); s += __shfl_xor(s, 8); s += __shfl_xor(s, 16); sq[j] = s; }
        LDS_WAIT(); asm volatile("" ::: "memory");
        float av[32];
#pragma unroll
        for (int r = 0; r < 32; ++r) av[r] = 0.f;
        const float* wp = P.w_mem_kv + (size_t)kb * 512 + hd * 64 + lane_;
#pragma unroll 4
        for (int k = 0; k < 128; k += 4) { float w[4];
#pragma unroll
            for (int i = 0; i < 4; ++i) w[i] = wp[(size_t)(k + i) * 512];
#pragma unroll
            for (int r = 0; r < 32; ++r) { const f32x4 a = *(const LAS f32x4*)(sx + r * 128 + k); av[r] += (a.x * w[0] + a.y * w[1]) + (a.z * w[2] + a.w * w[3]); } }
        LDS_WAIT(); asm volatile("" ::: "memory");
#pragma unroll
        for (int r = 0; r < 32; ++r) part[r * 64 + lane_] = av[r];
#pragma unroll
        for (int j = 0; j < 16; ++j) if ((lane_ & 31) == 0) part[2048 + 2 * j + (lane_ >> 5)] = sq[j];
        __syncthreads();
        float fv[4], rs[4];
#pragma unroll
        for (int r = 0; r < 4; ++r) { const int row = 4 * F.wave + r; float s = 0.f, q = 0.f;
#pragma unroll
            for (int w8 = 0; w8 < 8; ++w8) { const LAS float* pp = (const LAS float*)(F.lds + w8 * 16384); s += pp[row * 64 + lane_]; q += pp[2048 + row]; }
            rs[r] = 1.0f / sqrtf(q * (1.0f / D) + EPS); fv[r] = s * rs[r]; }
        const int row0 = r0 + 4 * F.wave, b = row0 / NMEM, mi = row0 % NMEM;
        if (hd < 4) {
#pragma unroll
            for (int r = 0; r < 4; ++r) { const float q = wave_sum(fv[r] * fv[r]); ((bf16_t*)(ws + WS_MK))[(size_t)(row0 + r) * 256 + head * 64 + lane_] = f2bf(fv[r] / sqrtf(q * (1.0f / HD) + EPS) * P.x_k_gain[lane_]); }
        } else {
#pragma unroll
            for (int r = 0; r < 4; ++r) ((bf16_t*)(ws + WS_MVT))[(size_t)(row0 + r) * 256 + head * 64 + lane_] = f2bf(fv[r]);
        }
        __syncthreads();
    }
    if (F.vcu == 0 && tid_ < 129) { float* BIAS = (float*)(ws + WS_BIAS);
        for (int g = 0; g < 3; ++g) for (int hh = 0; hh < 2; ++hh) BIAS[(g * 2 + hh) * 129 + tid_] = P.rel_bias[T5B[g][tid_] * 6 + g * 2 + hh] * LOG2E; }
    LAS float* scr = (LAS float*)(F.lds + F.wave * 16384);
    const int gw = F.vcu * 8 + F.wave, NGW = F.G * 8;
    const WItem items[9] = {
        {P.ffn1_w_gu, P.ffn1_norm, (bf16_t*)(ws + WS_WGU1), D, NGU, 1, D, 0}, {P.w_in, P.mix_norm, (bf16_t*)(ws + WS_WIN), D, INCOLS, 2, D, 0}, {P.ffn2_w_gu, P.ffn2_norm, (bf16_t*)(ws + WS_WGU2), D, NGU, 1, D, 0},
        {P.ffn1_w_down, nullptr, (bf16_t*)(ws + WS_WD1), FF, D, 0, FF, 0}, {P.ffn2_w_down, nullptr, (bf16_t*)(ws + WS_WD2), FF, D, 0, FF, 0}, {P.w_out, nullptr, (bf16_t*)(ws + WS_WOUT), D, D, 0, D, 0},
#if USE_FOLD
        {P.w_br_sb, nullptr, (bf16_t*)(ws + WS_WSB), 384, D, 0, NOC, 0}, {P.w_br_dil, nullptr, (bf16_t*)(ws + WS_WSB), 128, D, 0, NOC, 384}, {P.w_br_x, nullptr, (bf16_t*)(ws + WS_WSB), 256, D, 0, NOC, 512}};
#else
        {P.w_br_sb, nullptr, (bf16_t*)(ws + WS_WSB2), 384, D, 0, 384, 0}, {P.w_br_dil, nullptr, (bf16_t*)(ws + WS_WDIL), 128, D, 0, 128, 0}, {P.w_br_x, nullptr, (bf16_t*)(ws + WS_WX), 256, D, 0, 256, 0}};
#endif
    {
        int cum[10]; cum[0] = 0;
#pragma unroll
        for (int w = 0; w < 9; ++w) cum[w + 1] = cum[w] + (items[w].K / 64) * (items[w].N / 32);
        const int total = cum[9];
        float va[32], vb[32];
#define P0_LOCATE(G_, w_) int w_ = 0; _Pragma("unroll") for (int q_ = 1; q_ < 9; ++q_) w_ += ((G_) >= cum[q_]) ? 1 : 0
#define P0_LOAD(V_, G_) do { P0_LOCATE(G_, w__); const float* W__ = items[0].W; const float* g__ = items[0].gain; int N__ = items[0].N, c__ = 0; \
            _Pragma("unroll") for (int q_ = 1; q_ < 9; ++q_) if (w__ == q_) { W__ = items[q_].W; g__ = items[q_].gain; N__ = items[q_].N; c__ = cum[q_]; } \
            p0_item_load(V_, W__, g__, N__, (G_) - c__, lane_); } while (0)
#define P0_FINISH(V_, G_) do { P0_LOCATE(G_, w__); bf16_t* T__ = items[0].WT; int N__ = items[0].N, k__ = items[0].kind, l__ = items[0].ldk, o__ = items[0].koff, c__ = 0; \
            _Pragma("unroll") for (int q_ = 1; q_ < 9; ++q_) if (w__ == q_) { T__ = items[q_].WT; N__ = items[q_].N; k__ = items[q_].kind; l__ = items[q_].ldk; o__ = items[q_].koff; c__ = cum[q_]; } \
            p0_item_finish(V_, N__, T__, k__, l__, o__, scr, (G_) - c__, lane_); } while (0)
        int G = gw;
        if (G < total) P0_LOAD(va, G);
        for (; G < total; G += 2 * NGW) {
            if (G + NGW < total) P0_LOAD(vb, G + NGW);
            P0_FINISH(va, G);
            if (G + NGW < total) { if (G + 2 * NGW < total) P0_LOAD(va, G + 2 * NGW); P0_FINISH(vb, G + NGW); }
        }
#undef P0_LOCATE
#undef P0_LOAD
#undef P0_FINISH
    }
    for (int rpr_ = 0; rpr_ <= P0_REP_R; ++rpr_)
    for (int m = gw; m < M; m += 2 * NGW) { const int m2 = m + NGW;
        const GAS f32x4* x0 = (const GAS f32x4*)(P.x + (size_t)m * D) + lane_; const GAS f32x4* x1 = (const GAS f32x4*)(P.x + (size_t)(m2 < M ? m2 : m) * D) + lane_;
        f32x4 v0[4], v1[4]; float s0 = 0.f, s1 = 0.f;
#pragma unroll
        for (int j = 0; j < 4; ++j) { v0[j] = x0[64 * j]; v1[j] = x1[64 * j]; }
#pragma unroll
        for (int j = 0; j < 4; ++j) { s0 += (v0[j].x * v0[j].x + v0[j].y * v0[j].y) + (v0[j].z * v0[j].z + v0[j].w * v0[j].w); s1 += (v1[j].x * v1[j].x + v1[j].y * v1[j].y) + (v1[j].z * v1[j].z + v1[j].w * v1[j].w); }
        s0 = wave_sum(s0); s1 = wave_sum(s1);
        GAS unsigned long long* o0 = (GAS unsigned long long*)((bf16_t*)(ws + WS_XB) + (size_t)m * D) + lane_;
#pragma unroll
        for (int j = 0; j < 4; ++j) o0[64 * j] = (unsigned long long)pk2(v0[j].x, v0[j].y) | ((unsigned long long)pk2(v0[j].z, v0[j].w) << 32);
        if (lane_ == 0) ((float*)(ws + WS_RSTD0))[m] = 1.0f / sqrtf(s0 * (1.0f / D) + EPS);
        if (m2 < M) { GAS unsigned long long* o1 = (GAS unsigned long long*)((bf16_t*)(ws + WS_XB) + (size_t)m2 * D) + lane_;
#pragma unroll
            for (int j = 0; j < 4; ++j) o1[64 * j] = (unsigned long long)pk2(v1[j].x, v1[j].y) | ((unsigned long long)pk2(v1[j].z, v1[j].w) << 32);
            if (lane_ == 0) ((float*)(ws + WS_RSTD0))[m2] = 1.0f / sqrtf(s1 * (1.0f / D) + EPS); } }
}

#ifndef REP_MASK
#define REP_MASK 0x0
#endif
constexpr int NPHASE = 9;
struct Args { Ptrs P; int ph_lo, ph_hi, use_bar, rep; };
__global__ void __launch_bounds__(512, 2) mega_fwd(Args args) {
    extern __shared__ __attribute__((aligned(16))) unsigned char lds[];
    Frame F;
    F.lds = (LAS unsigned char*)lds;
    F.MISC = (volatile LAS unsigned*)(F.lds + MISC_OFF);
    F.wave = __builtin_amdgcn_readfirstlane(threadIdx.x >> 6);
    F.G = gridDim.x; { const int bx = blockIdx.x; F.vcu = (F.G % 8 == 0) ? (bx % 8) * (F.G / 8) + bx / 8 : bx; }
    const Ptrs& P = args.P;
    unsigned char* ws = P.ws;
    F.ctl = (gu32*)(ws + WS_CTL);
    for (int u = F.wave * 64 + lane_now(); u < (LDS_BYTES - LDSCTL_OFF) / 4; u += 512) ((LAS unsigned*)(F.lds + LDSCTL_OFF))[u] = 0u;
    __syncthreads();
    XcdBarrier bar; bar.wave = F.wave; bar.bar = (unsigned*)(F.ctl + CW_BAR); bar.x = 0; bar.st = nullptr;
    if (args.use_bar) bar = xcd_barrier_post((unsigned*)(F.ctl + CW_BAR), F.MISC + 8, F.wave);
    const int lo = args.ph_lo, hi = args.ph_hi;
#define IN(k) (lo <= (k) && (k) < hi)
#define SEAM(k) do { if (IN(k) && IN((k) + 1)) xcd_barrier(bar); } while (0)
    bf16_t *XB = (bf16_t*)(ws + WS_XB), *OC = (bf16_t*)P.out  , *H = (bf16_t*)(ws + WS_BIG), *QKV = H, *G = (bf16_t*)(ws + WS_G);
    bf16_t* MACC = (bf16_t*)(ws + WS_BIG); float *SS1 = (float*)(ws + WS_SS1), *SS2 = (float*)(ws + WS_SS2), *RSTD0 = (float*)(ws + WS_RSTD0);
    const int cblk = (int)blockIdx.x;

    _Pragma("unroll") for (int rp_ = 0; rp_ <= ((REP_MASK >> 0) & 1); ++rp_) if (IN(0)) { if (rp_) xcd_barrier(bar); p0_prologue(F, P); } SEAM(0);
    _Pragma("unroll") for (int rp_ = 0; rp_ <= ((REP_MASK >> 1) & 1); ++rp_) if (IN(1)) { if (rp_) xcd_barrier(bar); pg8::Gemm g{XB, (const bf16_t*)(ws + WS_WGU1), M, NGU, D, D}; pg8::StaticOrder So; So.init(M, NGU, F.G, cblk);
        pg8::EpiFfnUp E{H, RSTD0, nullptr}; pg8::gemm_phase(F.lds, g, So, E, F.wave); } SEAM(1);
    _Pragma("unroll") for (int rp_ = 0; rp_ <= ((REP_MASK >> 2) & 1); ++rp_) if (IN(2)) { if (rp_) xcd_barrier(bar); pg8::Gemm g{H, (const bf16_t*)(ws + WS_WD1), M, D, FF, FF}; pg8::StaticOrder So; So.init(M, D, F.G, cblk);
        pg8::EpiRes<false, false, true> E{P.x, nullptr, nullptr, XB, rp_ ? nullptr : SS1, 0.5f}; pg8::gemm_phase(F.lds, g, So, E, F.wave); } SEAM(2);
    _Pragma("unroll") for (int rp_ = 0; rp_ <= ((REP_MASK >> 3) & 1); ++rp_) if (IN(3)) { if (rp_) xcd_barrier(bar); pg8::Gemm g{XB, (const bf16_t*)(ws + WS_WIN), M, INCOLS, D, D}; pg8::StaticOrder So; So.init(M, INCOLS, F.G, cblk);
        pg8::EpiWin E{QKV, G, SS1, P.dil_q_gain, P.dil_k_gain, P.x_q_gain, nullptr, (bf16_t*)(ws + 57 * MiB)}; pg8::gemm_phase(F.lds, g, So, E, F.wave); } SEAM(3);
    _Pragma("unroll") for (int rp_ = 0; rp_ <= ((REP_MASK >> 4) & 1); ++rp_) if (IN(4)) { if (rp_) xcd_barrier(bar);
        LAS float* tbl = (LAS float*)(F.lds + att::LDS_TBL); const float* BIAS = (const float*)(ws + WS_BIAS); const int lane_ = lane_now();
        for (int e = F.wave * 64 + lane_; e < 6 * att::TBLN; e += 512) { const int t = e / att::TBLN, s = e % att::TBLN; tbl[e] = (s >= 1 && s <= 129) ? BIAS[t * 129 + s - 1] : att::NEG; }
        __syncthreads();
        LAS unsigned char* vst = F.lds + att::LDS_VST + F.wave * att::WSTAGE;
        const int gw = F.vcu * 8 + F.wave, NGW = F.G * 8;
        for (int rq_ = 0; rq_ <= P4_REP_DIL; ++rq_)
        for (int id = gw; id < 2048; id += NGW) att::dil_unit(id, QKV, OC, tbl, vst, lane_);
        for (int rq_ = 0; rq_ <= P4_REP_MEM; ++rq_)
        for (int id = gw; id < 4096; id += NGW) att::mem_unit(id, QKV, (const bf16_t*)(ws + WS_MK), (const bf16_t*)(ws + WS_MVT), OC, vst, lane_);
        for (int id = gw; id < 6144; id += NGW) att::sb_unit(id, QKV, OC, vst, lane_);
#if P4_REP_SB
        for (int id = gw; id < 6144; id += NGW) att::sb_unit<true>(id, QKV, (bf16_t*)(ws + 56 * MiB), vst, lane_);
#endif
        asm volatile("s_waitcnt vmcnt(0) lgkmcnt(0)" ::: "memory"); __syncthreads();
    } SEAM(4);
    _Pragma("unroll") for (int rp_ = 0; rp_ <= ((REP_MASK >> 5) & 1); ++rp_) if (IN(5)) { if (rp_) xcd_barrier(bar); pg8::StaticOrder So; So.init(M, D, F.G, cblk);
#if USE_FOLD
        { pg8::Gemm g{OC, (const bf16_t*)(ws + WS_WSB), M, D, NOC, NOC}; pg8::EpiMerge E{G}; pg8::gemm_phase(F.lds, g, So, E, F.wave); } } SEAM(5);
#else
        _Pragma("unroll") for (int r5_ = 0; r5_ <= P5_REP; ++r5_) {
          { pg8::Gemm g{OC, (const bf16_t*)(ws + WS_WSB2), M, D, 384, NOC}; pg8::EpiBranch<0> E{G, MACC}; pg8::gemm_phase(F.lds, g, So, E, F.wave); }
          { pg8::Gemm g{OC + 384, (const bf16_t*)(ws + WS_WDIL), M, D, 128, NOC}; pg8::EpiBranch<1> E{G, MACC}; pg8::gemm_phase(F.lds, g, So, E, F.wave); }
        }
        { pg8::Gemm g{OC + 512, (const bf16_t*)(ws + WS_WX), M, D, 256, NOC}; pg8::EpiBranch<2> E{G, MACC}; pg8::gemm_phase(F.lds, g, So, E, F.wave); } } SEAM(5);
#endif
    _Pragma("unroll") for (int rp_ = 0; rp_ <= ((REP_MASK >> 6) & 1); ++rp_) if (IN(6)) { if (rp_) xcd_barrier(bar); pg8::Gemm g{G, (const bf16_t*)(ws + WS_WOUT), M, D, D, NGATE}; pg8::StaticOrder So; So.init(M, D, F.G, cblk);
        pg8::EpiRes<true, false, true> E{nullptr, XB, nullptr, XB, SS2, 1.0f}; pg8::gemm_phase(F.lds, g, So, E, F.wave); } SEAM(6);
    _Pragma("unroll") for (int rp_ = 0; rp_ <= ((REP_MASK >> 7) & 1); ++rp_) if (IN(7)) { if (rp_) xcd_barrier(bar); pg8::Gemm g{XB, (const bf16_t*)(ws + WS_WGU2), M, NGU, D, D}; pg8::StaticOrder So; So.init(M, NGU, F.G, cblk);
        pg8::EpiFfnUp E{H, nullptr, SS2}; pg8::gemm_phase(F.lds, g, So, E, F.wave); } SEAM(7);
    _Pragma("unroll") for (int rp_ = 0; rp_ <= ((REP_MASK >> 8) & 1); ++rp_) if (IN(8)) { if (rp_) xcd_barrier(bar); pg8::Gemm g{H, (const bf16_t*)(ws + WS_WD2), M, D, FF, FF}; pg8::StaticOrder So; So.init(M, D, F.G, cblk);
        pg8::EpiRes<true, true, false> E{nullptr, XB, P.out, nullptr, nullptr, 0.5f}; pg8::gemm_phase(F.lds, g, So, E, F.wave); }
#undef IN
#undef SEAM
}

#ifndef MEGA_MASK
#define MEGA_MASK 0x1ff
#endif
#ifndef ONE_LAUNCH
#define ONE_LAUNCH 1
#endif
extern "C" void kernel_launch(void* const* d_in, const int* in_sizes, int n_in, void* d_out, int out_size, void* d_ws, size_t ws_size, hipStream_t stream) {
    static int grid = 0;
    if (grid == 0) {
        if (n_in != 21 || out_size != M * D || ws_size < WS_END) { fprintf(stderr, "kernel_launch: unexpected shapes (n_in %d out %d ws %zu)\n", n_in, out_size, ws_size); grid = -1; return; }
        int dev = 0, cus = 0, per_cu = 0;
        if (hipGetDevice(&dev) != hipSuccess || hipDeviceGetAttribute(&cus, hipDeviceAttributeMultiprocessorCount, dev) != hipSuccess) { grid = -1; return; }
        if (hipFuncSetAttribute((const void*)mega_fwd, hipFuncAttributeMaxDynamicSharedMemorySize, LDS_BYTES) != hipSuccess) { fprintf(stderr, "kernel_launch: hipFuncSetAttribute failed\n"); grid = -1; return; }
        if (hipOccupancyMaxActiveBlocksPerMultiprocessor(&per_cu, (const void*)mega_fwd, 512, LDS_BYTES) != hipSuccess || per_cu < 1) { fprintf(stderr, "kernel_launch: occupancy query says %d blocks per CU\n", per_cu); grid = -1; (void)hipGetLastError(); return; }
        (void)hipGetLastError();
        grid = cus;
    }
    if (grid < 0) return;
    Args a{};
    { const float** pp = (const float**)&a.P; for (int i = 0; i < 21; ++i) pp[i] = (const float*)d_in[i]; }
    a.P.out = (float*)d_out; a.P.ws = (unsigned char*)d_ws;
    unsigned char* ws = a.P.ws; const Ptrs& P = a.P;
    (void)hipMemsetAsync(ws + WS_CTL, 0, CTL_ZERO_BYTES, stream);
    if (ONE_LAUNCH && MEGA_MASK == 0x1ff) { a.ph_lo = 0; a.ph_hi = NPHASE; a.use_bar = 1; hipLaunchKernelGGL(mega_fwd, dim3(grid), dim3(512), LDS_BYTES, stream, a); return; }
    bf16_t* MACC = (bf16_t*)(ws + WS_BIG); float *SS1 = (float*)(ws + WS_SS1), *SS2 = (float*)(ws + WS_SS2), *RSTD0 = (float*)(ws + WS_RSTD0), *BIAS = (float*)(ws + WS_BIAS);
    bf16_t *MK = (bf16_t*)(ws + WS_MK), *MVT = (bf16_t*)(ws + WS_MVT), *XB = (bf16_t*)(ws + WS_XB), *OC = XB, *H = (bf16_t*)(ws + WS_BIG), *QKV = H, *G = (bf16_t*)(ws + WS_G);
    for (int p = 0; p < NPHASE; ++p) {
        const bool mega = (MEGA_MASK >> p) & 1;
        if (mega || (p == 0 && MEGA_MASK != 0)) { a.ph_lo = p; a.ph_hi = p + 1; a.use_bar = 0; hipLaunchKernelGGL(mega_fwd, dim3(grid), dim3(512), LDS_BYTES, stream, a); }
        if (mega) continue;
        switch (p) {
        case 0: nv::rowprep<<<M / 4, 256, 0, stream>>>(P.x, XB, RSTD0); nv::bias_tab<<<1, 192, 0, stream>>>(P.rel_bias, BIAS); nv::memkv<<<MROWS, 512, 0, stream>>>(P.mem, P.mem_norm, P.w_mem_kv, P.x_k_gain, MK, MVT); break;
        case 1: nv::ffn_up<<<dim3(FF / 64, M / 64), 256, 0, stream>>>(XB, P.ffn1_w_gu, P.ffn1_norm, RSTD0, nullptr, H); break;
        case 2: nv::gemm_res<<<dim3(D / 64, M / 64), 256, 0, stream>>>(H, FF, FF, P.ffn1_w_down, P.x, 0.5f, P.out, XB, SS1); break;
        case 3: nv::win<<<dim3(INCOLS / 64, M / 64), 256, 0, stream>>>(XB, P.w_in, P.mix_norm, SS1, P.dil_q_gain, P.dil_k_gain, P.x_q_gain, QKV, G); break;
        case 4: nv::sb_attn<<<dim3(S / 64, 6, NB), 64, 0, stream>>>(QKV, OC); nv::dil_attn<<<dim3(S / 64, 2, NB), 64, 0, stream>>>(QKV, BIAS, OC); nv::mem_attn<<<dim3(S / 64, 4, NB), 64, 0, stream>>>(QKV, MK, MVT, OC); break;
        case 5: nv::merge<<<dim3(D / 64, M / 64), 256, 0, stream>>>(OC, P.w_br_sb, P.w_br_dil, P.w_br_x, G); break;
        case 6: nv::gemm_res<<<dim3(D / 64, M / 64), 256, 0, stream>>>(G, NGATE, D, P.w_out, P.out, 1.0f, P.out, XB, SS2); break;
        case 7: nv::ffn_up<<<dim3(FF / 64, M / 64), 256, 0, stream>>>(XB, P.ffn2_w_gu, P.ffn2_norm, nullptr, SS2, H); break;
        case 8: nv::gemm_res<<<dim3(D / 64, M / 64), 256, 0, stream>>>(H, FF, FF, P.ffn2_w_down, P.out, 0.5f, P.out, nullptr, nullptr); break;
        }
    }
}
```

Before: 1.776 ms.

## Remove fallback kernels, add nontemporal epilogue stores, widen row-prep batching

Deletes the unused naive per-phase kernel path and always launches the single persistent megakernel. GEMM epilogue stores for H, gate and QKV outputs become nontemporal, so streaming intermediates are less likely to evict reused data from cache. The x row-prep loop now handles four rows per wave iteration instead of two, to get more loads in flight. It also adds compile-time switches for an alternate GEMM k-tile schedule and a dry-run dilated-attention repeat, both of which are off or unchanged by default.

```diff
diff --git a/kernel.hip b/kernel.hip
--- a/kernel.hip
+++ b/kernel.hip
@@ -40,163 +40,9 @@
     float* out; unsigned char* ws;
 };
 
-namespace nv {
-__global__ void __launch_bounds__(256) rowprep(const float* x, bf16_t* XB, float* RSTD) {
-    const int row = blockIdx.x * 4 + (threadIdx.x >> 6), lane = threadIdx.x & 63;
-    const float* xr = x + (size_t)row * D; float s = 0.f;
-    for (int c = lane; c < D; c += 64) { const float v = xr[c]; s += v * v; XB[(size_t)row * D + c] = f2bf(v); }
-    for (int o = 1; o < 64; o <<= 1) s += __shfl_xor(s, o);
-    if (lane == 0) RSTD[row] = 1.0f / sqrtf(s * (1.0f / D) + EPS);
-}
-__global__ void bias_tab(const float* rel_bias, float* BIAS) {
-    const int i = threadIdx.x; if (i >= 129) return;
-    for (int g = 0; g < 3; ++g) for (int hh = 0; hh < 2; ++hh) BIAS[(g * 2 + hh) * 129 + i] = rel_bias[T5B[g][i] * 6 + g * 2 + hh] * LOG2E;
-}
-__device__ __forceinline__ void tile_mm(float (&acc)[4][4], const bf16_t* A, int lda, const float* W, int ldw, int wcol, const float* gain, int K, int row0, float* sA, float* sB) {
-    const int tid = threadIdx.x, ty = tid >> 4, tx = tid & 15;
-    for (int k0 = 0; k0 < K; k0 += 16) {
-        { const int r = tid >> 2, kk = (tid & 3) * 4; const bf16_t* ap = A + (size_t)(row0 + r) * lda + k0 + kk;
-          for (int i = 0; i < 4; ++i) sA[(kk + i) * 65 + r] = bf2f(ap[i]); }
-        { const int k = tid >> 4, n = (tid & 15) * 4; const float g = gain ? gain[k0 + k] : 1.0f; const float* wp = W + (size_t)(k0 + k) * ldw + wcol + n;
-          for (int j = 0; j < 4; ++j) sB[k * 64 + n + j] = wp[j] * g; }
-        __syncthreads();
-#pragma unroll
-        for (int k = 0; k < 16; ++k) { float a[4], b[4];
-#pragma unroll
-            for (int i = 0; i < 4; ++i) a[i] = sA[k * 65 + ty * 4 + i];
-#pragma unroll
-            for (int j = 0; j < 4; ++j) b[j] = sB[k * 64 + tx * 4 + j];
-#pragma unroll
-            for (int i = 0; i < 4; ++i)
-#pragma unroll
-                for (int j = 0; j < 4; ++j) acc[i][j] += a[i] * b[j]; }
-        __syncthreads();
-    }
-}
-#define NV_TILE_DECL __shared__ float sA[16 * 65]; __shared__ float sB[16 * 64]; const int tid = threadIdx.x, ty = tid >> 4, tx = tid & 15; const int row0 = blockIdx.y * 64, col0 = blockIdx.x * 64;
-#define NV_ZERO(a) for (int i = 0; i < 4; ++i) for (int j = 0; j < 4; ++j) a[i][j] = 0.f;
-
-__global__ void __launch_bounds__(256) ffn_up(const bf16_t* A, const float* W, const float* gain, const float* RSTD, const float* SS, bf16_t* H) {
-    NV_TILE_DECL; float a[4][4], b[4][4]; NV_ZERO(a); NV_ZERO(b);
-    tile_mm(a, A, D, W, NGU, col0, gain, D, row0, sA, sB);
-    tile_mm(b, A, D, W, NGU, FF + col0, gain, D, row0, sA, sB);
-    for (int i = 0; i < 4; ++i) { const int row = row0 + ty * 4 + i; const float r = RSTD ? RSTD[row] : 1.0f / sqrtf(SS[row] * (1.0f / D) + EPS);
-        for (int j = 0; j < 4; ++j) { const float av = a[i][j] * r, bv = b[i][j] * r; const float h = av / (1.0f + __expf(-av)) * bv; H[(size_t)row * FF + col0 + tx * 4 + j] = f2bf(h); } }
-}
-__global__ void __launch_bounds__(256) gemm_res(const bf16_t* A, int lda, int K, const float* W, const float* res, float alpha, float* out, bf16_t* XB, float* SS) {
-    NV_TILE_DECL; float a[4][4]; NV_ZERO(a);
-    tile_mm(a, A, lda, W, D, col0, nullptr, K, row0, sA, sB);
-    for (int i = 0; i < 4; ++i) { const int row = row0 + ty * 4 + i; float s = 0.f;
-        for (int j = 0; j < 4; ++j) { const size_t o = (size_t)row * D + col0 + tx * 4 + j; const float v = res[o] + alpha * a[i][j]; out[o] = v; if (XB) XB[o] = f2bf(v); s += v * v; }
-        if (SS) { s += __shfl_xor(s, 1); s += __shfl_xor(s, 2); s += __shfl_xor(s, 4); s += __shfl_xor(s, 8); if (tx == 0) atomicAdd(SS + row, s); } }
-}
-__global__ void __launch_bounds__(256) win(const bf16_t* A, const float* W, const float* gain, const float* SS, const float* gq, const float* gk, const float* gxq, bf16_t* QKV, bf16_t* G) {
-    NV_TILE_DECL; float a[4][4]; NV_ZERO(a);
-    tile_mm(a, A, D, W, INCOLS, col0, gain, D, row0, sA, sB);
-    const int head = col0 / 64;
-    for (int i = 0; i < 4; ++i) { const int row = row0 + ty * 4 + i; const float r = 1.0f / sqrtf(SS[row] * (1.0f / D) + EPS); float s = 0.f;
-        for (int j = 0; j < 4; ++j) { a[i][j] *= r; s += a[i][j] * a[i][j]; }
-        s += __shfl_xor(s, 1); s += __shfl_xor(s, 2); s += __shfl_xor(s, 4); s += __shfl_xor(s, 8);
-        const float hr = 1.0f / sqrtf(s * (1.0f / HD) + EPS);
-        for (int j = 0; j < 4; ++j) { const int d = tx * 4 + j; float v = a[i][j];
-            if (head >= 40) { G[(size_t)row * NGATE + (col0 - NQKV) + d] = f2bf(1.0f / (1.0f + __expf(-v))); continue; }
-            if (head < 6) v *= QSCALE;
-            else if (head >= 18 && head < 24) v = v * hr * gq[d] * QSCALE;
-            else if (head >= 24 && head < 30) v = v * hr * gk[d];
-            else if (head >= 36) v = v * hr * gxq[d] * QSCALE;
-            QKV[(size_t)row * NQKV + col0 + d] = f2bf(v); } }
-}
-__global__ void __launch_bounds__(512) memkv(const float* mem, const float* gmem, const float* W, const float* gxk, bf16_t* MK, bf16_t* MVT) {
-    __shared__ float sx[D]; __shared__ float red[8];
-    const int row = blockIdx.x, tid = threadIdx.x, lane = tid & 63, w = tid >> 6; float s = 0.f;
-    for (int c = tid; c < D; c += 512) { const float v = mem[(size_t)row * D + c]; s += v * v; sx[c] = v * gmem[c]; }
-    for (int o = 1; o < 64; o <<= 1) s += __shfl_xor(s, o);
-    if (lane == 0) red[w] = s; __syncthreads();
-    float tot = 0.f; for (int i = 0; i < 8; ++i) tot += red[i];
-    const float r = 1.0f / sqrtf(tot * (1.0f / D) + EPS);
-    float acc = 0.f; for (int k = 0; k < D; ++k) acc += sx[k] * W[(size_t)k * 512 + tid];
-    acc *= r;
-    const int b = row / NMEM, m = row % NMEM, head = w & 3, d = lane;
-    if (w < 4) { float q = acc * acc; for (int o = 1; o < 64; o <<= 1) q += __shfl_xor(q, o);
-        MK[(size_t)row * 256 + head * 64 + d] = f2bf(acc / sqrtf(q * (1.0f / HD) + EPS) * gxk[d]); }
-    else MVT[((size_t)(b * 4 + head) * 64 + d) * NMEM + m] = f2bf(acc);
-}
-__device__ __forceinline__ void load_row64(float (&v)[64], const bf16_t* p) {
-    const uint4* p4 = (const uint4*)p;
-#pragma unroll
-    for (int i = 0; i < 8; ++i) { const uint4 u = p4[i]; const unsigned w[4] = {u.x, u.y, u.z, u.w};
-#pragma unroll
-        for (int j = 0; j < 4; ++j) { v[i * 8 + j * 2] = __uint_as_float(w[j] << 16); v[i * 8 + j * 2 + 1] = __uint_as_float(w[j] & 0xffff0000u); } }
-}
-__global__ void __launch_bounds__(64) sb_attn(const bf16_t* QKV, bf16_t* OC) {
-    const int t = blockIdx.x * 64 + threadIdx.x, h = blockIdx.y, b = blockIdx.z;
-    float q[64], o[64]; load_row64(q, QKV + (size_t)(b * S + t) * NQKV + h * 64);
-#pragma unroll
-    for (int d = 0; d < 64; ++d) o[d] = 0.f;
-    float after = 0.f;
-    for (int s = blockIdx.x * 64 + 62; s >= 0; --s) {
-        const bf16_t* kp = QKV + (size_t)(b * S + s) * NQKV + 384 + h * 64; const bf16_t* vp = kp + 384;
-        float kv[64]; load_row64(kv, kp); float z = 0.f;
-#pragma unroll
-        for (int d = 0; d < 64; ++d) z += q[d] * kv[d];
-        const float e = exp2f(-fabsf(z)), l2 = log2f(1.0f + e), sp = fmaxf(z, 0.f) + l2, lb = z - sp;
-        const bool on = s < t; const float a = on ? exp2f(lb + after) : 0.f; if (on) after -= sp;
-        load_row64(kv, vp);
-#pragma unroll
-        for (int d = 0; d < 64; ++d) o[d] += a * kv[d];
-    }
-    bf16_t* op = OC + (size_t)(b * S + t) * NOC + h * 64;
-#pragma unroll
-    for (int d = 0; d < 64; ++d) op[d] = f2bf(o[d]);
-}
-__global__ void __launch_bounds__(64) dil_attn(const bf16_t* QKV, const float* BIAS, bf16_t* OC) {
-    const int t = blockIdx.x * 64 + threadIdx.x, hh = blockIdx.y, b = blockIdx.z;
-    float o[64];
-#pragma unroll
-    for (int d = 0; d < 64; ++d) o[d] = 0.f;
-    float mx = -1e30f, Z = 0.f;
-    for (int g = 0; g < 3; ++g) { const int dl = g == 0 ? 1 : (g == 1 ? 4 : 16); const int head = g * 2 + hh;
-        float q[64]; load_row64(q, QKV + (size_t)(b * S + t) * NQKV + 1152 + head * 64);
-        for (int i = 0; i <= 128; ++i) { const int pos = t - dl * i; if (pos < 0) break;
-            const bf16_t* kp = QKV + (size_t)(b * S + pos) * NQKV + 1536 + head * 64; float kv[64]; load_row64(kv, kp); float z = 0.f;
-#pragma unroll
-            for (int d = 0; d < 64; ++d) z += q[d] * kv[d];
-            z += BIAS[(g * 2 + hh) * 129 + i];
-            const float mn = fmaxf(mx, z), al = exp2f(mx - mn), p = exp2f(z - mn); mx = mn; Z = Z * al + p;
-            load_row64(kv, kp + 384);
-#pragma unroll
-            for (int d = 0; d < 64; ++d) o[d] = o[d] * al + p * kv[d]; } }
-    const float rz = 1.0f / Z; bf16_t* op = OC + (size_t)(b * S + t) * NOC + 384 + hh * 64;
-#pragma unroll
-    for (int d = 0; d < 64; ++d) op[d] = f2bf(o[d] * rz);
-}
-__global__ void __launch_bounds__(64) mem_attn(const bf16_t* QKV, const bf16_t* MK, const bf16_t* MVT, bf16_t* OC) {
-    const int t = blockIdx.x * 64 + threadIdx.x, head = blockIdx.y, b = blockIdx.z;
-    float q[64], o[64]; load_row64(q, QKV + (size_t)(b * S + t) * NQKV + 2304 + head * 64);
-#pragma unroll
-    for (int d = 0; d < 64; ++d) o[d] = 0.f;
-    float mx = -1e30f, Z = 0.f;
-    for (int m = 0; m < NMEM; ++m) { float kv[64]; load_row64(kv, MK + (size_t)(b * NMEM + m) * 256 + head * 64); float z = 0.f;
-#pragma unroll
-        for (int d = 0; d < 64; ++d) z += q[d] * kv[d];
-        const float mn = fmaxf(mx, z), al = exp2f(mx - mn), p = exp2f(z - mn); mx = mn; Z = Z * al + p;
-#pragma unroll
-        for (int d = 0; d < 64; ++d) o[d] = o[d] * al + p * bf2f(MVT[((size_t)(b * 4 + head) * 64 + d) * NMEM + m]); }
-    const float rz = 1.0f / Z; bf16_t* op = OC + (size_t)(b * S + t) * NOC + 512 + head * 64;
-#pragma unroll
-    for (int d = 0; d < 64; ++d) op[d] = f2bf(o[d] * rz);
-}
-__global__ void __launch_bounds__(256) merge(const bf16_t* OC, const float* Wsb, const float* Wdil, const float* Wx, bf16_t* G) {
-    NV_TILE_DECL; float a0[4][4], a1[4][4], a2[4][4]; NV_ZERO(a0); NV_ZERO(a1); NV_ZERO(a2);
-    tile_mm(a0, OC, NOC, Wsb, D, col0, nullptr, 384, row0, sA, sB);
-    tile_mm(a1, OC + 384, NOC, Wdil, D, col0, nullptr, 128, row0, sA, sB);
-    tile_mm(a2, OC + 512, NOC, Wx, D, col0, nullptr, 256, row0, sA, sB);
-    for (int i = 0; i < 4; ++i) { const int row = row0 + ty * 4 + i;
-        for (int j = 0; j < 4; ++j) { bf16_t* gp = G + (size_t)row * NGATE + col0 + tx * 4 + j;
-            const float v = bf2f(gp[0]) * a0[i][j] + bf2f(gp[D]) * a1[i][j] + bf2f(gp[2 * D]) * a2[i][j]; gp[0] = f2bf(v); } }
-}
-}
-
+#ifndef PG8_USE_SP2
+#define PG8_USE_SP2 1
+#endif
 namespace pg8 {
 #define PG8_LAS __attribute__((address_space(3)))
 typedef short bf16x8 __attribute__((ext_vector_type(8)));
@@ -243,7 +89,7 @@
 #pragma unroll
                     for (int i = 0; i < 4; ++i) { const float a = acc[ai][0][m][n][i] * r, b = acc[ai][1][m][n][i] * r; h[n * 4 + i] = a * fast_sigmoid(a) * b; }
                 u32x4 w; w.x = cvt_pk_bf16(h[0], h[1]); w.y = cvt_pk_bf16(h[2], h[3]); w.z = cvt_pk_bf16(h[4], h[5]); w.w = cvt_pk_bf16(h[6], h[7]);
-                *(u32x4*)(H + (size_t)row * FF + col0) = w; }
+                __builtin_nontemporal_store(w, (u32x4*)(H + (size_t)row * FF + col0)); }
     }
 };
 template <bool RES_BF16, bool OUT_F32, bool OUT_BF16> struct EpiRes {
@@ -298,7 +144,7 @@
 #pragma unroll
                     for (int bj = 0; bj < 2; ++bj) { const f32x4 v0 = acc[ai][bj][m][0] * r, v1 = acc[ai][bj][m][1] * r; u32x4 w;
                         w.x = cvt_pk_bf16(v0[0], v0[1]); w.y = cvt_pk_bf16(v0[2], v0[3]); w.z = cvt_pk_bf16(v1[0], v1[1]); w.w = cvt_pk_bf16(v1[2], v1[3]);
-                        *(u32x4*)(dry ? dry + ((fr + 16 * fq) * 8) : G + (size_t)row * NGATE + col0 + bj * 32) = w; } }
+                        __builtin_nontemporal_store(w, (u32x4*)(G + (size_t)row * NGATE + col0 + bj * 32)); } }
             return;
         }
         const int head = 4 * u.pn + wc;
@@ -323,7 +169,7 @@
 #pragma unroll
                 for (int bj = 0; bj < 2; ++bj) { const f32x4 v0 = v[bj][0] * mul[bj][0] * hr, v1 = v[bj][1] * mul[bj][1] * hr; u32x4 w;
                     w.x = cvt_pk_bf16(v0[0], v0[1]); w.y = cvt_pk_bf16(v0[2], v0[3]); w.z = cvt_pk_bf16(v1[0], v1[1]); w.w = cvt_pk_bf16(v1[2], v1[3]);
-                    *(u32x4*)(dry ? dry + ((fr + 16 * fq) * 8) : QKV + (size_t)row * QKVP + head * 64 + bj * 32 + 8 * fq) = w; } }
+                    __builtin_nontemporal_store(w, (u32x4*)(QKV + (size_t)row * QKVP + head * 64 + bj * 32 + 8 * fq)); } }
     }
 };
 template <int STEP> struct EpiBranch {
@@ -428,6 +274,30 @@
 #define PG8_WAIT_L(n) asm volatile("s_waitcnt lgkmcnt(" #n ")" ::: "memory")
 #define PG8_BAR __builtin_amdgcn_s_barrier()
 #define PG8_SCHED __builtin_amdgcn_sched_barrier(0)
+#if !PG8_USE_SP2
+#define PG8_KTILE2(t) do { \
+            const bool last = (t == nt - 2); \
+            const char* a1 = cA + (size_t)(t + 1) * kstep; \
+            const char* a2 = last ? nA : cA + (size_t)(t + 2) * kstep; const char* b2 = last ? nB : cB + (size_t)(t + 2) * kstep; \
+            const char* a3 = a2 + kstep; const char* b3 = b2 + kstep; \
+            PG8_LDB(B0, 0, 0); PG8_SCHED; PG8_LDA(At, 0, 0); PG8_STAGE(PG8_SA(1, 1), a1 + hsA, voffA); \
+            PG8_WAIT_L(8); PG8_BAR; PG8_WAIT_L(0); PG8_MMA(0, 0, At, B0); PG8_BAR; PG8_SCHED; \
+            PG8_LDB(B1, 0, 1); PG8_STAGE(PG8_SB(0, 0), b2, voffB); \
+            PG8_BAR; PG8_WAIT_L(0); PG8_MMA(0, 1, At, B1); PG8_BAR; \
+            PG8_LDA(At, 0, 1); PG8_STAGE(PG8_SA(0, 0), a2, voffA); \
+            PG8_BAR; PG8_WAIT_L(0); PG8_MMA(1, 0, At, B0); PG8_BAR; PG8_SCHED; \
+            PG8_STAGE(PG8_SB(0, 1), b2 + hsB, voffB); \
+            PG8_WAIT_V(6); PG8_BAR; PG8_MMA(1, 1, At, B1); PG8_BAR; \
+            PG8_LDB(B0, 1, 0); PG8_SCHED; PG8_LDA(At, 1, 0); PG8_STAGE(PG8_SA(0, 1), a2 + hsA, voffA); \
+            PG8_WAIT_L(8); PG8_BAR; PG8_WAIT_L(0); PG8_MMA(0, 0, At, B0); PG8_BAR; PG8_SCHED; \
+            PG8_LDB(B1, 1, 1); PG8_STAGE(PG8_SB(1, 0), b3, voffB); \
+            PG8_BAR; PG8_WAIT_L(0); PG8_MMA(0, 1, At, B1); PG8_BAR; \
+            PG8_LDA(At, 1, 1); PG8_STAGE(PG8_SA(1, 0), a3, voffA); \
+            PG8_BAR; PG8_WAIT_L(0); PG8_MMA(1, 0, At, B0); PG8_BAR; PG8_SCHED; \
+            PG8_STAGE(PG8_SB(1, 1), b3 + hsB, voffB); \
+            PG8_WAIT_V(6); PG8_BAR; PG8_MMA(1, 1, At, B1); PG8_BAR; \
+        } while (0)
+#else
 #define PG8_KTILE2(t) do { \
             const bool last = (t == nt - 2); \
             const char* a1 = cA + (size_t)(t + 1) * kstep; \
@@ -442,6 +312,7 @@
             PG8_LDA(At, 1, 1); PG8_STAGE(PG8_SB(1, 0), b3, voffB); PG8_STAGE(PG8_SB(1, 1), b3 + hsB, voffB); PG8_STAGE(PG8_SA(1, 0), a3, voffA); \
             PG8_WAIT_V(8); PG8_WAIT_L(0); PG8_BAR; PG8_MMA(1, 0, At, B0); PG8_MMA(1, 1, At, B1); PG8_BAR; PG8_SCHED; \
         } while (0)
+#endif
     Unit cur, nxt; int ui = 0;
     if (!S.next(0, cur)) return;
     f32x4 acc[2][2][4][2];
@@ -455,9 +326,15 @@
                 for (int n = 0; n < 2; ++n) acc[a][b][m][n] = (f32x4){0.f, 0.f, 0.f, 0.f};
     bf16x8 At[4][2], B0[2][2], B1[2][2];
     const char* cA = (const char*)g.A + (size_t)cur.pm * tsA; const char* cB = (const char*)g.Bt + (size_t)cur.pn * tsB;
+#if PG8_USE_SP2
     PG8_STAGE(PG8_SB(0, 0), cB, voffB); PG8_STAGE(PG8_SB(0, 1), cB + hsB, voffB); PG8_STAGE(PG8_SA(0, 0), cA, voffA); PG8_STAGE(PG8_SA(0, 1), cA + hsA, voffA);
     if (wr == 1) PG8_BAR;
     PG8_WAIT_V(2); PG8_BAR;
+#else
+    PG8_STAGE(PG8_SB(0, 0), cB, voffB); PG8_STAGE(PG8_SA(0, 0), cA, voffA); PG8_STAGE(PG8_SB(0, 1), cB + hsB, voffB); PG8_STAGE(PG8_SA(0, 1), cA + hsA, voffA);
+    if (wr == 1) PG8_BAR;
+    PG8_WAIT_V(4); PG8_BAR;
+#endif
     PG8_STAGE(PG8_SB(1, 0), cB + kstep, voffB); PG8_STAGE(PG8_SA(1, 0), cA + kstep, voffA); PG8_STAGE(PG8_SB(1, 1), cB + hsB + kstep, voffB);
     PG8_WAIT_V(6); PG8_BAR;
     for (;;) {
@@ -646,7 +523,7 @@
 }
 
 __device__ __forceinline__ void dil_tile(int T, int& g, int& kt) { if (T < 5) { g = 2; kt = T; } else if (T < 13) { g = 1; kt = T - 5; } else { g = 0; kt = T - 13; } }
-__device__ __forceinline__ void dil_unit(int id, const bf16_t* QKV, bf16_t* OC, ATT_LAS const float* tbl, ATT_LAS unsigned char* vst, int lane) {
+template <bool DRY = false> __device__ __forceinline__ void dil_unit(int id, const bf16_t* QKV, bf16_t* OC, ATT_LAS const float* tbl, ATT_LAS unsigned char* vst, int lane) {
     asm volatile("" : "+v"(lane));
     const int b = id >> 9, hh = (id >> 8) & 1, blk = (id >> 4) & 15, res = id & 15, i = lane & 31, hi = lane >> 5;
     const int tb = 512 * blk + res, tq = tb + 16 * i;
@@ -668,7 +545,7 @@
         const bool skip = Jt0 + 31 < 0;
         asm volatile("s_waitcnt lgkmcnt(0)" ::: "memory");
         if (!skip) stage_tile(vst, tr, lane);
-        if (T + 2 < 33) DIL_LOAD(tr, T + 2);
+        if (T + 2 < 33 && !DRY) DIL_LOAD(tr, T + 2);
         if (skip) return;
         ATT_LAS const float* tb_g = tbl + (g * 2 + hh) * TBLN + 1;
         asm volatile("s_waitcnt lgkmcnt(0)" ::: "memory");
@@ -691,7 +568,7 @@
     }
 #undef DIL_LOAD
     float Z; { const auto rr = __builtin_amdgcn_permlane32_swap(__float_as_uint(zl), __float_as_uint(zl), false, false); Z = __uint_as_float(rr[0]) + __uint_as_float(rr[1]); }
-    store_o(o, 1.0f / Z, OC + (size_t)(b * S + tq) * NOC + 384 + hh * 64, hi);
+    store_o(o, 1.0f / Z, OC + (size_t)(DRY ? ((b * S + tq) & 4095) : (b * S + tq)) * NOC + 384 + hh * 64, hi);
 }
 
 __device__ __forceinline__ void mem_unit(int id, const bf16_t* QKV, const bf16_t* MK, const bf16_t* MV, bf16_t* OC, ATT_LAS unsigned char* vst, int lane) {
@@ -956,23 +833,22 @@
 #undef P0_LOAD
 #undef P0_FINISH
     }
-    for (int rpr_ = 0; rpr_ <= P0_REP_R; ++rpr_)
-    for (int m = gw; m < M; m += 2 * NGW) { const int m2 = m + NGW;
-        const GAS f32x4* x0 = (const GAS f32x4*)(P.x + (size_t)m * D) + lane_; const GAS f32x4* x1 = (const GAS f32x4*)(P.x + (size_t)(m2 < M ? m2 : m) * D) + lane_;
-        f32x4 v0[4], v1[4]; float s0 = 0.f, s1 = 0.f;
-#pragma unroll
-        for (int j = 0; j < 4; ++j) { v0[j] = x0[64 * j]; v1[j] = x1[64 * j]; }
-#pragma unroll
-        for (int j = 0; j < 4; ++j) { s0 += (v0[j].x * v0[j].x + v0[j].y * v0[j].y) + (v0[j].z * v0[j].z + v0[j].w * v0[j].w); s1 += (v1[j].x * v1[j].x + v1[j].y * v1[j].y) + (v1[j].z * v1[j].z + v1[j].w * v1[j].w); }
-        s0 = wave_sum(s0); s1 = wave_sum(s1);
-        GAS unsigned long long* o0 = (GAS unsigned long long*)((bf16_t*)(ws + WS_XB) + (size_t)m * D) + lane_;
-#pragma unroll
-        for (int j = 0; j < 4; ++j) o0[64 * j] = (unsigned long long)pk2(v0[j].x, v0[j].y) | ((unsigned long long)pk2(v0[j].z, v0[j].w) << 32);
-        if (lane_ == 0) ((float*)(ws + WS_RSTD0))[m] = 1.0f / sqrtf(s0 * (1.0f / D) + EPS);
-        if (m2 < M) { GAS unsigned long long* o1 = (GAS unsigned long long*)((bf16_t*)(ws + WS_XB) + (size_t)m2 * D) + lane_;
-#pragma unroll
-            for (int j = 0; j < 4; ++j) o1[64 * j] = (unsigned long long)pk2(v1[j].x, v1[j].y) | ((unsigned long long)pk2(v1[j].z, v1[j].w) << 32);
-            if (lane_ == 0) ((float*)(ws + WS_RSTD0))[m2] = 1.0f / sqrtf(s1 * (1.0f / D) + EPS); } }
+    for (int m = gw; m < M; m += 4 * NGW) {
+        f32x4 v[4][4];
+#pragma unroll
+        for (int q = 0; q < 4; ++q) { const int mq = (m + q * NGW < M) ? m + q * NGW : m; const GAS f32x4* xr = (const GAS f32x4*)(P.x + (size_t)mq * D) + lane_;
+#pragma unroll
+            for (int j = 0; j < 4; ++j) v[q][j] = xr[64 * j]; }
+#pragma unroll
+        for (int q = 0; q < 4; ++q) { const int mq = m + q * NGW; if (mq < M) { float s = 0.f;
+#pragma unroll
+            for (int j = 0; j < 4; ++j) s += (v[q][j].x * v[q][j].x + v[q][j].y * v[q][j].y) + (v[q][j].z * v[q][j].z + v[q][j].w * v[q][j].w);
+            s = wave_sum(s);
+            GAS unsigned long long* o8 = (GAS unsigned long long*)((bf16_t*)(ws + WS_XB) + (size_t)mq * D) + lane_;
+#pragma unroll
+            for (int j = 0; j < 4; ++j) o8[64 * j] = (unsigned long long)pk2(v[q][j].x, v[q][j].y) | ((unsigned long long)pk2(v[q][j].z, v[q][j].w) << 32);
+            if (lane_ == 0) ((float*)(ws + WS_RSTD0))[mq] = 1.0f / sqrtf(s * (1.0f / D) + EPS); } }
+    }
 }
 
 #ifndef REP_MASK
@@ -1014,8 +890,10 @@
         __syncthreads();
         LAS unsigned char* vst = F.lds + att::LDS_VST + F.wave * att::WSTAGE;
         const int gw = F.vcu * 8 + F.wave, NGW = F.G * 8;
-        for (int rq_ = 0; rq_ <= P4_REP_DIL; ++rq_)
         for (int id = gw; id < 2048; id += NGW) att::dil_unit(id, QKV, OC, tbl, vst, lane_);
+#if P4_REP_DIL
+        for (int id = gw; id < 2048; id += NGW) att::dil_unit<true>(id, QKV, (bf16_t*)(ws + 56 * MiB), tbl, vst, lane_);
+#endif
         for (int rq_ = 0; rq_ <= P4_REP_MEM; ++rq_)
         for (int id = gw; id < 4096; id += NGW) att::mem_unit(id, QKV, (const bf16_t*)(ws + WS_MK), (const bf16_t*)(ws + WS_MVT), OC, vst, lane_);
         for (int id = gw; id < 6144; id += NGW) att::sb_unit(id, QKV, OC, vst, lane_);
@@ -1044,12 +922,6 @@
 #undef SEAM
 }
 
-#ifndef MEGA_MASK
-#define MEGA_MASK 0x1ff
-#endif
-#ifndef ONE_LAUNCH
-#define ONE_LAUNCH 1
-#endif
 extern "C" void kernel_launch(void* const* d_in, const int* in_sizes, int n_in, void* d_out, int out_size, void* d_ws, size_t ws_size, hipStream_t stream) {
     static int grid = 0;
     if (grid == 0) {
@@ -1065,25 +937,9 @@
     Args a{};
     { const float** pp = (const float**)&a.P; for (int i = 0; i < 21; ++i) pp[i] = (const float*)d_in[i]; }
     a.P.out = (float*)d_out; a.P.ws = (unsigned char*)d_ws;
-    unsigned char* ws = a.P.ws; const Ptrs& P = a.P;
+    unsigned char* ws = a.P.ws;
     (void)hipMemsetAsync(ws + WS_CTL, 0, CTL_ZERO_BYTES, stream);
-    if (ONE_LAUNCH && MEGA_MASK == 0x1ff) { a.ph_lo = 0; a.ph_hi = NPHASE; a.use_bar = 1; hipLaunchKernelGGL(mega_fwd, dim3(grid), dim3(512), LDS_BYTES, stream, a); return; }
-    bf16_t* MACC = (bf16_t*)(ws + WS_BIG); float *SS1 = (float*)(ws + WS_SS1), *SS2 = (float*)(ws + WS_SS2), *RSTD0 = (float*)(ws + WS_RSTD0), *BIAS = (float*)(ws + WS_BIAS);
-    bf16_t *MK = (bf16_t*)(ws + WS_MK), *MVT = (bf16_t*)(ws + WS_MVT), *XB = (bf16_t*)(ws + WS_XB), *OC = XB, *H = (bf16_t*)(ws + WS_BIG), *QKV = H, *G = (bf16_t*)(ws + WS_G);
-    for (int p = 0; p < NPHASE; ++p) {
-        const bool mega = (MEGA_MASK >> p) & 1;
-        if (mega || (p == 0 && MEGA_MASK != 0)) { a.ph_lo = p; a.ph_hi = p + 1; a.use_bar = 0; hipLaunchKernelGGL(mega_fwd, dim3(grid), dim3(512), LDS_BYTES, stream, a); }
-        if (mega) continue;
-        switch (p) {
-        case 0: nv::rowprep<<<M / 4, 256, 0, stream>>>(P.x, XB, RSTD0); nv::bias_tab<<<1, 192, 0, stream>>>(P.rel_bias, BIAS); nv::memkv<<<MROWS, 512, 0, stream>>>(P.mem, P.mem_norm, P.w_mem_kv, P.x_k_gain, MK, MVT); break;
-        case 1: nv::ffn_up<<<dim3(FF / 64, M / 64), 256, 0, stream>>>(XB, P.ffn1_w_gu, P.ffn1_norm, RSTD0, nullptr, H); break;
-        case 2: nv::gemm_res<<<dim3(D / 64, M / 64), 256, 0, stream>>>(H, FF, FF, P.ffn1_w_down, P.x, 0.5f, P.out, XB, SS1); break;
-        case 3: nv::win<<<dim3(INCOLS / 64, M / 64), 256, 0, stream>>>(XB, P.w_in, P.mix_norm, SS1, P.dil_q_gain, P.dil_k_gain, P.x_q_gain, QKV, G); break;
-        case 4: nv::sb_attn<<<dim3(S / 64, 6, NB), 64, 0, stream>>>(QKV, OC); nv::dil_attn<<<dim3(S / 64, 2, NB), 64, 0, stream>>>(QKV, BIAS, OC); nv::mem_attn<<<dim3(S / 64, 4, NB), 64, 0, stream>>>(QKV, MK, MVT, OC); break;
-        case 5: nv::merge<<<dim3(D / 64, M / 64), 256, 0, stream>>>(OC, P.w_br_sb, P.w_br_dil, P.w_br_x, G); break;
-        case 6: nv::gemm_res<<<dim3(D / 64, M / 64), 256, 0, stream>>>(G, NGATE, D, P.w_out, P.out, 1.0f, P.out, XB, SS2); break;
-        case 7: nv::ffn_up<<<dim3(FF / 64, M / 64), 256, 0, stream>>>(XB, P.ffn2_w_gu, P.ffn2_norm, nullptr, SS2, H); break;
-        case 8: nv::gemm_res<<<dim3(D / 64, M / 64), 256, 0, stream>>>(H, FF, FF, P.ffn2_w_down, P.out, 0.5f, P.out, nullptr, nullptr); break;
-        }
-    }
-}
+    a.ph_lo = 0; a.ph_hi = NPHASE; a.use_bar = 1;
+    hipLaunchKernelGGL(mega_fwd, dim3(grid), dim3(512), LDS_BYTES, stream, a);
+    return;
+}
```

After: 1.773 ms. About the same (-0.2%).
